# Kernel tuning notes

Measured on AMD Instinct MI355X. Metric: run time of the kernel, lower is better.

The kernel has to match this reference:

```python
"""Hybrid bidirectional encoder trunk: DEPTH layers, each made of three sandwich-normalised sub-layers.

  1. parallel head-group token mixer: one combined input projection whose columns are partitioned
     among (A) windowed grouped-query softmax attention (+-128 tokens, banded 128-blocks, learned
     per-head sink logit, shared T5 relative-position bias), (B) bidirectional chunked gated linear
     attention (GLA, low-rank forget gate, per-head group norm, swish output gate) and (C) a centred
     width-4 depthwise conv followed by a bidirectional Griffin RG-LRU with a GeLU gate branch;
     head-group outputs are concatenated and sent through one output projection.
  2. cross-attention (4 heads) from the sequence into 256 fixed memory tokens.
  3. dense squared-ReLU MLP (hidden 4*D_MODEL).
Inputs : x (BATCH, SEQ, D_MODEL) float32, mem (BATCH, 256, D_MODEL) float32, plus per-layer weights.
Output : (BATCH, SEQ, D_MODEL).
"""
import math
import jax, jax.numpy as jnp
from jax import lax
import numpy as np

D_MODEL = 2048
BATCH = 4
SEQ = 2048
DEPTH = 4

MEM_LEN = 256
A_HEAD_DIM = 128
A_HEADS = D_MODEL // 256
A_KV_HEADS = A_HEADS // 4
A_GROUP = A_HEADS // A_KV_HEADS
WINDOW = 128
BLOCK = 128
N_BUCKETS = 32
MAX_DISTANCE = 128
B_HEADS = D_MODEL // 512
B_KEY_DIM = 64
B_VAL_DIM = 128
GATE_RANK = 16
GATE_TAU = 16.0
GLA_CHUNK = 16
C_WIDTH = D_MODEL // 4
C_BLOCKS = 4
C_BLOCK_DIM = C_WIDTH // C_BLOCKS
CONV_WIDTH = 4
CONV_LEFT = 2
LRU_C = 8.0
X_HEADS = 4
X_HEAD_DIM = D_MODEL // X_HEADS
D_FF = 4 * D_MODEL
EPS = 1e-6
NEG_INF = -1e30

A_Q = A_HEADS * A_HEAD_DIM
A_KV = A_KV_HEADS * A_HEAD_DIM
B_QK = B_HEADS * B_KEY_DIM
B_V = B_HEADS * B_VAL_DIM
SPLIT_SIZES = (A_Q, A_KV, A_KV, B_QK, B_QK, B_V, B_V, GATE_RANK, GATE_RANK, C_WIDTH, C_WIDTH)
D_IN = sum(SPLIT_SIZES)
D_MIX = A_Q + B_V + C_WIDTH


def rmsnorm(x, g):
    xf = x.astype(jnp.float32)
    y = xf * lax.rsqrt(jnp.mean(jnp.square(xf), axis=-1, keepdims=True) + EPS)
    return (y * g.astype(jnp.float32)).astype(x.dtype)


def t5_bucket(rel):
    nb = N_BUCKETS // 2
    max_exact = nb // 2
    ret = jnp.where(rel > 0, nb, 0)
    n = jnp.abs(rel)
    nf = jnp.maximum(n, 1).astype(jnp.float32)
    large = max_exact + (jnp.log(nf / max_exact) / math.log(MAX_DISTANCE / max_exact)
                         * (nb - max_exact)).astype(jnp.int32)
    large = jnp.minimum(large, nb - 1)
    return ret + jnp.where(n < max_exact, n, large)


def windowed_gqa(q, k, v, rel_table, sink):
    bsz, seq = q.shape[:2]
    nblk = seq // BLOCK
    qb = q.reshape(bsz, nblk, BLOCK, A_KV_HEADS, A_GROUP, A_HEAD_DIM)

    def band(t):
        tp = jnp.pad(t, ((0, 0), (BLOCK, BLOCK), (0, 0), (0, 0)))
        tp = tp.reshape(bsz, nblk + 2, BLOCK, A_KV_HEADS, A_HEAD_DIM)
        return jnp.concatenate([tp[:, :-2], tp[:, 1:-1], tp[:, 2:]], axis=2)

    kb, vb = band(k), band(v)
    s = jnp.einsum('bnqhgd,bnkhd->bnhgqk', qb, kb).astype(jnp.float32) * (A_HEAD_DIM ** -0.5)
    qi = jnp.arange(BLOCK)[:, None]
    kj = jnp.arange(3 * BLOCK)[None, :]
    rel = kj - BLOCK - qi
    bias = rel_table.astype(jnp.float32)[t5_bucket(rel)]
    bias = jnp.transpose(bias, (2, 0, 1)).reshape(A_KV_HEADS, A_GROUP, BLOCK, 3 * BLOCK)
    kpos = jnp.arange(nblk)[:, None] * BLOCK + jnp.arange(3 * BLOCK)[None, :] - BLOCK
    valid = (jnp.abs(rel) <= WINDOW)[None] & ((kpos >= 0) & (kpos < seq))[:, None, :]
    s = jnp.where(valid[None, :, None, None], s + bias, NEG_INF)
    sink_col = jnp.broadcast_to(sink.astype(jnp.float32).reshape(A_KV_HEADS, A_GROUP, 1, 1),
                                s.shape[:-1] + (1,))
    p = jax.nn.softmax(jnp.concatenate([s, sink_col], axis=-1), axis=-1)[..., :-1]
    o = jnp.einsum('bnhgqk,bnkhd->bnqhgd', p.astype(v.dtype), vb)
    return o.reshape(bsz, seq, A_Q)


def gla_chunked(q, k, v, log_a, inclusive):
    bsz, nh, seq, dk = q.shape
    dv = v.shape[-1]
    nc = seq // GLA_CHUNK
    q = q.reshape(bsz, nh, nc, GLA_CHUNK, dk)
    k = k.reshape(bsz, nh, nc, GLA_CHUNK, dk)
    log_a = log_a.reshape(bsz, nh, nc, GLA_CHUNK, dk)
    v = v.reshape(bsz, nh, nc, GLA_CHUNK, dv)
    b = jnp.cumsum(log_a, axis=3)
    idx = jnp.arange(GLA_CHUNK)
    mask = (idx[:, None] >= idx[None, :]) if inclusive else (idx[:, None] > idx[None, :])
    m3 = mask[:, :, None]
    diff = b[:, :, :, :, None, :] - b[:, :, :, None, :, :]
    decay = jnp.where(m3, jnp.exp(jnp.where(m3, diff, 0.0)), 0.0)
    attn = jnp.einsum('bhnid,bhnjd,bhnijd->bhnij', q, k, decay)
    o = jnp.einsum('bhnij,bhnjd->bhnid', attn, v)
    b_last = b[:, :, :, -1, :]
    u = jnp.einsum('bhncd,bhnce->bhnde', k * jnp.exp(b_last[:, :, :, None, :] - b), v)

    def step(state, xs):
        dec, un = xs
        return dec[..., None] * state + un, state

    s0 = jnp.zeros((bsz, nh, dk, dv), jnp.float32)
    _, s_prev = lax.scan(step, s0, (jnp.moveaxis(jnp.exp(b_last), 2, 0), jnp.moveaxis(u, 2, 0)))
    s_prev = jnp.moveaxis(s_prev, 0, 2)
    o = o + jnp.einsum('bhncd,bhnde->bhnce', q * jnp.exp(b), s_prev)
    return o.reshape(bsz, nh, seq, dv)


def gla_mixer(q, k, v, g, zf, zb, w2f, b2f, w2b, b2b, gn):
    bsz, seq = q.shape[:2]
    f32 = jnp.float32

    def heads(t, d):
        return t.astype(f32).reshape(bsz, seq, B_HEADS, d).transpose(0, 2, 1, 3)

    qh = heads(q, B_KEY_DIM) * (B_KEY_DIM ** -0.5)
    kh = heads(k, B_KEY_DIM)
    vh = heads(v, B_VAL_DIM)
    la_f = heads(jax.nn.log_sigmoid(zf.astype(f32) @ w2f.astype(f32) + b2f.astype(f32)) / GATE_TAU, B_KEY_DIM)
    la_b = heads(jax.nn.log_sigmoid(zb.astype(f32) @ w2b.astype(f32) + b2b.astype(f32)) / GATE_TAU, B_KEY_DIM)
    o_f = gla_chunked(qh, kh, vh, la_f, True)
    flip = lambda t: jnp.flip(t, axis=2)
    o_b = flip(gla_chunked(flip(qh), flip(kh), flip(vh), flip(la_b), False))
    o = o_f + o_b
    o = o * lax.rsqrt(jnp.mean(jnp.square(o), axis=-1, keepdims=True) + EPS)
    o = o.transpose(0, 2, 1, 3).reshape(bsz, seq, B_V) * gn.astype(f32)
    return (o * jax.nn.silu(g.astype(f32))).astype(q.dtype)


def linear_scan(a, u, reverse):
    def combine(l, r):
        return (l[0] * r[0], r[0] * l[1] + r[1])
    _, h = lax.associative_scan(combine, (a, u), reverse=reverse, axis=1)
    return h


def rglru_mixer(xc, y, conv_w, conv_b, w_a, b_a, w_x, b_x, lam):
    bsz, seq, _ = xc.shape
    f32 = jnp.float32
    xp = jnp.pad(xc, ((0, 0), (CONV_LEFT, CONV_WIDTH - 1 - CONV_LEFT), (0, 0)))
    xconv = sum(xp[:, j:j + seq] * conv_w[j] for j in range(CONV_WIDTH)) + conv_b
    xf = xconv.astype(f32)
    xblk = xf.reshape(bsz, seq, C_BLOCKS, C_BLOCK_DIM)
    r = jax.nn.sigmoid(jnp.einsum('btgi,sgij->sbtgj', xblk, w_a.astype(f32)).reshape(2, bsz, seq, C_WIDTH)
                       + b_a.astype(f32)[:, None, None])
    i = jax.nn.sigmoid(jnp.einsum('btgi,sgij->sbtgj', xblk, w_x.astype(f32)).reshape(2, bsz, seq, C_WIDTH)
                       + b_x.astype(f32)[:, None, None])
    log_a = -LRU_C * r * jax.nn.softplus(-lam.astype(f32))[:, None, None]
    a = jnp.exp(log_a)
    u = jnp.sqrt(-jnp.expm1(2.0 * log_a)) * (i * xf[None])
    h = linear_scan(a[0], u[0], False) + linear_scan(a[1], u[1], True)
    return (h * jax.nn.gelu(y.astype(f32))).astype(xc.dtype)


def cross_attention(xn, memn, wq, wk, wv, wo):
    bsz, seq, _ = xn.shape
    mlen = memn.shape[1]
    q = (xn @ wq).reshape(bsz, seq, X_HEADS, X_HEAD_DIM)
    k = (memn @ wk).reshape(bsz, mlen, X_HEADS, X_HEAD_DIM)
    v = (memn @ wv).reshape(bsz, mlen, X_HEADS, X_HEAD_DIM)
    s = jnp.einsum('bthd,bmhd->bhtm', q, k).astype(jnp.float32) * (X_HEAD_DIM ** -0.5)
    p = jax.nn.softmax(s, axis=-1)
    o = jnp.einsum('bhtm,bmhd->bthd', p.astype(v.dtype), v).reshape(bsz, seq, D_MODEL)
    return o @ wo


def setup_inputs(seed: int = 0) -> dict:
    key = jax.random.key(seed)
    ks = jax.random.split(key, 32)
    f32 = jnp.float32
    L = DEPTH

    def nrm(k, shape, scale):
        return jax.random.normal(k, shape, f32) * scale

    def gain(k, shape):
        return 1.0 + 0.05 * jax.random.normal(k, shape, f32)

    a_init = jax.random.uniform(ks[17], (L, 2, C_WIDTH), f32, 0.9, 0.999) ** (1.0 / LRU_C)
    lru_lambda = jnp.log(a_init) - jnp.log1p(-a_init)
    return {
        'x': nrm(ks[0], (BATCH, SEQ, D_MODEL), 1.0),
        'mem': nrm(ks[1], (BATCH, MEM_LEN, D_MODEL), 1.0),
        'rel_bias': nrm(ks[2], (N_BUCKETS, A_HEADS), 0.5),
        'w_in': nrm(ks[3], (L, D_MODEL, D_IN), D_MODEL ** -0.5),
        'w_out': nrm(ks[4], (L, D_MIX, D_MODEL), D_MIX ** -0.5),
        'attn_sink': nrm(ks[5], (L, A_HEADS), 0.5),
        'gla_w2_f': nrm(ks[6], (L, GATE_RANK, B_QK), GATE_RANK ** -0.5),
        'gla_b2_f': nrm(ks[7], (L, B_QK), 0.1),
        'gla_w2_b': nrm(ks[8], (L, GATE_RANK, B_QK), GATE_RANK ** -0.5),
        'gla_b2_b': nrm(ks[9], (L, B_QK), 0.1),
        'gla_norm': gain(ks[10], (L, B_V)),
        'conv_w': nrm(ks[11], (L, CONV_WIDTH, C_WIDTH), CONV_WIDTH ** -0.5),
        'conv_b': nrm(ks[12], (L, C_WIDTH), 0.02),
        'lru_wa': nrm(ks[13], (L, 2, C_BLOCKS, C_BLOCK_DIM, C_BLOCK_DIM), C_BLOCK_DIM ** -0.5),
        'lru_ba': nrm(ks[14], (L, 2, C_WIDTH), 0.1),
        'lru_wx': nrm(ks[15], (L, 2, C_BLOCKS, C_BLOCK_DIM, C_BLOCK_DIM), C_BLOCK_DIM ** -0.5),
        'lru_bx': nrm(ks[16], (L, 2, C_WIDTH), 0.1),
        'lru_lambda': lru_lambda,
        'xq': nrm(ks[18], (L, D_MODEL, D_MODEL), D_MODEL ** -0.5),
        'xk': nrm(ks[19], (L, D_MODEL, D_MODEL), D_MODEL ** -0.5),
        'xv': nrm(ks[20], (L, D_MODEL, D_MODEL), D_MODEL ** -0.5),
        'xo': nrm(ks[21], (L, D_MODEL, D_MODEL), D_MODEL ** -0.5),
        'w_up': nrm(ks[22], (L, D_MODEL, D_FF), D_MODEL ** -0.5),
        'w_down': nrm(ks[23], (L, D_FF, D_MODEL), D_FF ** -0.5),
        'norm_mix_pre': gain(ks[24], (L, D_MODEL)),
        'norm_mix_post': gain(ks[25], (L, D_MODEL)),
        'norm_mem': gain(ks[26], (L, D_MODEL)),
        'norm_x_pre': gain(ks[27], (L, D_MODEL)),
        'norm_x_post': gain(ks[28], (L, D_MODEL)),
        'norm_ff_pre': gain(ks[29], (L, D_MODEL)),
        'norm_ff_post': gain(ks[30], (L, D_MODEL)),
    }


def reference(x, mem, rel_bias, w_in, w_out, attn_sink, gla_w2_f, gla_b2_f, gla_w2_b, gla_b2_b,
              gla_norm, conv_w, conv_b, lru_wa, lru_ba, lru_wx, lru_bx, lru_lambda,
              xq, xk, xv, xo, w_up, w_down, norm_mix_pre, norm_mix_post, norm_mem,
              norm_x_pre, norm_x_post, norm_ff_pre, norm_ff_post):
    bsz, seq, _ = x.shape
    offsets = np.cumsum(SPLIT_SIZES)[:-1].tolist()
    for l in range(DEPTH):
        h = rmsnorm(x, norm_mix_pre[l])
        aq, ak, av, bq, bk, bv, bg, zf, zb, cx, cy = jnp.split(h @ w_in[l], offsets, axis=-1)
        oa = windowed_gqa(aq.reshape(bsz, seq, A_HEADS, A_HEAD_DIM),
                          ak.reshape(bsz, seq, A_KV_HEADS, A_HEAD_DIM),
                          av.reshape(bsz, seq, A_KV_HEADS, A_HEAD_DIM),
                          rel_bias, attn_sink[l])
        ob = gla_mixer(bq, bk, bv, bg, zf, zb, gla_w2_f[l], gla_b2_f[l], gla_w2_b[l], gla_b2_b[l], gla_norm[l])
        oc = rglru_mixer(cx, cy, conv_w[l], conv_b[l], lru_wa[l], lru_ba[l], lru_wx[l], lru_bx[l], lru_lambda[l])
        mixed = jnp.concatenate([oa, ob.astype(oa.dtype), oc.astype(oa.dtype)], axis=-1) @ w_out[l]
        x = x + rmsnorm(mixed, norm_mix_post[l])
        h = rmsnorm(x, norm_x_pre[l])
        memn = rmsnorm(mem, norm_mem[l])
        x = x + rmsnorm(cross_attention(h, memn, xq[l], xk[l], xv[l], xo[l]), norm_x_post[l])
        h = rmsnorm(x, norm_ff_pre[l])
        ff = jnp.square(jax.nn.relu(h @ w_up[l])) @ w_down[l]
        x = x + rmsnorm(ff, norm_ff_post[l])
    return x
```

## Files before the change

kernel.hip:

```cpp
#include <hip/hip_runtime.h>
#include <cstdint>
#include <cstdio>

namespace pg8 {
#define PG8_LAS __attribute__((address_space(3)))
typedef unsigned short bf16_t;
typedef short bf16x8 __attribute__((ext_vector_type(8)));
typedef float f32x4 __attribute__((ext_vector_type(4)));
typedef unsigned u32x4 __attribute__((ext_vector_type(4)));
constexpr int BM = 256, BK = 64, HALF = 128, HTB = HALF * BK * 2  , STAGE_BYTES = 8 * HTB, NXCD = 8, WGM = 8;

__host__ __device__ __forceinline__ int lds_byte(int r, int c) { const int st = (r >> 4) * 2 + (c >> 5), rr = r & 15, cc = c & 31, ob = rr * 64 + cc * 2; return st * 1024 + (ob ^ (((ob >> 9) & 1) << 5)); }
__host__ __device__ __forceinline__ void stage_rc(int b, int& R, int& C) { const int st = b / 1024, sb = b % 1024, swz = sb ^ (((sb >> 9) & 1) << 5); R = (st >> 1) * 16 + swz / 64; C = (st & 1) * 32 + (swz % 64) / 2; }
__host__ __device__ __forceinline__ int perm32(int rho) { const int n = rho >> 4, i = rho & 15; return 8 * (i >> 2) + 4 * n + (i & 3); }

struct Unit { int pm, pn, om, on, kind; };
struct Gemm { const bf16_t* A; const bf16_t* Bt; int M, N, K; };

struct StaticOrder {
    int nM, nN, nwg, G, c;
    __host__ __device__ void init(int M, int N, int G_, int c_) { nM = M / BM; nN = N / BM; nwg = nM * nN; G = G_; c = c_; }
    __host__ __device__ bool next(int i, Unit& u) const {
        const long L = (long)i * G + c; if (L >= nwg) return false;
        int wgid = (int)L; { const int q = nwg / NXCD, r = nwg % NXCD, xcd = wgid % NXCD, off = wgid / NXCD; wgid = (xcd < r ? xcd * (q + 1) : r * (q + 1) + (xcd - r) * q) + off; }
        const int nig = WGM * nN, gid = wgid / nig, fm = gid * WGM, gsz = (nM - fm) < WGM ? (nM - fm) : WGM;
        u.pm = fm + ((wgid % nig) % gsz); u.pn = (wgid % nig) / gsz; u.om = u.pm; u.on = u.pn; u.kind = 0; return true;
    }
    __device__ __forceinline__ void a_ready(const Unit&) const {}
    __device__ __forceinline__ void done(const Unit&) const {}
};
struct KvOrder {
    int G, c, NL, l0, memn_p0, memn_ps, xk_p0, xv_p0, w_ps;
    __host__ __device__ bool next(int i, Unit& u) const {
        const long L = (long)i * G + c; if (L >= (long)NL * 64) return false;
        const int l = (int)L / 64, r = (int)L % 64;
        if (r < 32) { const int pm = r & 3, pn = r >> 2; u.kind = 0; u.pm = memn_p0 + l * memn_ps + pm; u.pn = xk_p0 + l * w_ps + pn; u.om = (l0 + l) * 4 + pm; u.on = pn; }
        else { const int q = r - 32, pm = q & 7, pn = q >> 3; u.kind = 1; u.pm = xv_p0 + l * w_ps + pm; u.pn = memn_p0 + l * memn_ps + pn; u.om = (l0 + l) * 8 + pm; u.on = pn; }
        return true;
    }
    __device__ __forceinline__ void a_ready(const Unit&) const {}
    __device__ __forceinline__ void done(const Unit&) const {}
};

__device__ __forceinline__ unsigned cvt_pk_bf16(float lo, float hi) { unsigned r; asm volatile("v_cvt_pk_bf16_f32 %0, %1, %2" : "=v"(r) : "v"(lo), "v"(hi)); return r; }

template <int ACT  > struct EpiBf16 {
    static constexpr bool PERM = true, AFTER_DRAIN = false;
    bf16_t* O; int ldc; bf16_t* O1; int ldc1;
    __device__ __forceinline__ void operator()(const f32x4 (&acc)[2][2][4][2], const Unit& u, int wr, int wc, int fr, int fq) const {
        bf16_t* base = u.kind ? O1 : O; const int ld = u.kind ? ldc1 : ldc;
        const int row0 = u.om * BM + wr * 64 + fr, col0 = u.on * BM + wc * 32 + 8 * fq;
#pragma unroll
        for (int ai = 0; ai < 2; ++ai)
#pragma unroll
            for (int m = 0; m < 4; ++m) { bf16_t* rowp = base + (size_t)(row0 + ai * HALF + m * 16) * ld + col0;
#pragma unroll
                for (int bj = 0; bj < 2; ++bj) { f32x4 v0 = acc[ai][bj][m][0], v1 = acc[ai][bj][m][1];
                    if (ACT == 1) {
#pragma unroll
                        for (int j = 0; j < 4; ++j) { const float a = fmaxf(v0[j], 0.f), b = fmaxf(v1[j], 0.f); v0[j] = a * a; v1[j] = b * b; } }
                    u32x4 w; w.x = cvt_pk_bf16(v0[0], v0[1]); w.y = cvt_pk_bf16(v0[2], v0[3]); w.z = cvt_pk_bf16(v1[0], v1[1]); w.w = cvt_pk_bf16(v1[2], v1[3]);
                    *(u32x4*)(rowp + bj * HALF) = w; } }
    }
};
struct EpiF32 {
    static constexpr bool PERM = false, AFTER_DRAIN = false;
    float* C; int ldc;
    __device__ __forceinline__ void operator()(const f32x4 (&acc)[2][2][4][2], const Unit& u, int wr, int wc, int fr, int fq) const {
        const int row0 = u.om * BM + wr * 64 + fr, col0 = u.on * BM + wc * 32 + 4 * fq;
#pragma unroll
        for (int ai = 0; ai < 2; ++ai)
#pragma unroll
            for (int m = 0; m < 4; ++m) { float* rowp = C + (size_t)(row0 + ai * HALF + m * 16) * ldc + col0;
#pragma unroll
                for (int bj = 0; bj < 2; ++bj)
#pragma unroll
                    for (int n = 0; n < 2; ++n) *(f32x4*)(rowp + bj * HALF + n * 16) = acc[ai][bj][m][n]; }
    }
};

template <class Epi, class Sched, bool ALIGN_EPI = false, bool SP2 = false>
__device__ __forceinline__ void gemm_phase(PG8_LAS unsigned char* lds, const Gemm g, const Sched& S, const Epi& E) {
    int tid_ = threadIdx.x; asm volatile("" : "+v"(tid_));
    const int tid = tid_, wid = __builtin_amdgcn_readfirstlane(tid >> 6), lane = tid & 63, wr = wid >> 2, wc = wid & 3, fr = lane & 15, fq = lane >> 4;
    const int K = g.K, nt = K / BK;
    unsigned voffA[2], voffB[2];
#pragma unroll
    for (int i = 0; i < 2; ++i) { int R, C; stage_rc(tid * 16 + i * 8192, R, C); const int Rb = Epi::PERM ? ((R & ~31) + perm32(R & 31)) : R;
        voffA[i] = (unsigned)(R * K + C) * 2u; voffB[i] = (unsigned)(Rb * K + C) * 2u; }
    const size_t kstep = (size_t)(BK * 2);
    const size_t hstep = (size_t)HALF * K * 2;
    const size_t tstep = 2 * hstep;
    const unsigned ldsw = (unsigned)wid * 1024u;
    const int aoff = lds_byte(wr * 64 + fr, fq * 8), boff = lds_byte(wc * 32 + fr, fq * 8);
#define PG8_SA(b, h) (((b) * 2 + (h)) * HTB)
#define PG8_SB(b, h) ((4 + (b) * 2 + (h)) * HTB)
#define PG8_STAGE(bufoff, gbase, voff) do { _Pragma("unroll") for (int _i = 0; _i < 2; ++_i) \
        __builtin_amdgcn_global_load_lds((const unsigned*)((const char*)(gbase) + (voff)[_i]), (PG8_LAS unsigned*)(lds + (bufoff) + ldsw + _i * 8192), 16, 0, 0); } while (0)
#define PG8_LDA(dst, b, h) do { _Pragma("unroll") for (int m = 0; m < 4; ++m) _Pragma("unroll") for (int k = 0; k < 2; ++k) dst[m][k] = *(const PG8_LAS bf16x8*)(lds + PG8_SA(b, h) + aoff + m * 2048 + k * 1024); } while (0)
#define PG8_LDB(dst, b, h) do { _Pragma("unroll") for (int n = 0; n < 2; ++n) _Pragma("unroll") for (int k = 0; k < 2; ++k) dst[n][k] = *(const PG8_LAS bf16x8*)(lds + PG8_SB(b, h) + boff + n * 2048 + k * 1024); } while (0)
#define PG8_MMA(ai, bj, At, Bt) do { __builtin_amdgcn_s_setprio(1); _Pragma("unroll") for (int m = 0; m < 4; ++m) _Pragma("unroll") for (int n = 0; n < 2; ++n) _Pragma("unroll") for (int k = 0; k < 2; ++k) \
        acc[ai][bj][m][n] = __builtin_amdgcn_mfma_f32_16x16x32_bf16(Bt[n][k], At[m][k], acc[ai][bj][m][n], 0, 0, 0); __builtin_amdgcn_s_setprio(0); } while (0)
#define PG8_WAIT_V(n) asm volatile("s_waitcnt vmcnt(" #n ")" ::: "memory")
#define PG8_WAIT_L(n) asm volatile("s_waitcnt lgkmcnt(" #n ")" ::: "memory")
#define PG8_BAR __builtin_amdgcn_s_barrier()
#define PG8_SCHED __builtin_amdgcn_sched_barrier(0)
    Unit cur, nxt; int ui = 0;
    if (!S.next(0, cur)) return;
    f32x4 acc[2][2][4][2];
#pragma unroll
    for (int a = 0; a < 2; ++a)
#pragma unroll
        for (int b = 0; b < 2; ++b)
#pragma unroll
            for (int m = 0; m < 4; ++m)
#pragma unroll
                for (int n = 0; n < 2; ++n) acc[a][b][m][n] = (f32x4){0.f, 0.f, 0.f, 0.f};
    bf16x8 At[4][2], B0[2][2], B1[2][2];
    const char* cA = (const char*)g.A + (size_t)cur.pm * tstep; const char* cB = (const char*)g.Bt + (size_t)cur.pn * tstep;
    S.a_ready(cur);
    if constexpr (SP2) {
        PG8_STAGE(PG8_SB(0, 0), cB, voffB); PG8_STAGE(PG8_SB(0, 1), cB + hstep, voffB); PG8_STAGE(PG8_SA(0, 0), cA, voffA); PG8_STAGE(PG8_SA(0, 1), cA + hstep, voffA);
        if (wr == 1) PG8_BAR;
        PG8_WAIT_V(2); PG8_BAR;
        PG8_STAGE(PG8_SB(1, 0), cB + kstep, voffB); PG8_STAGE(PG8_SA(1, 0), cA + kstep, voffA); PG8_STAGE(PG8_SB(1, 1), cB + hstep + kstep, voffB);
        PG8_WAIT_V(6); PG8_BAR;
    } else {
        PG8_STAGE(PG8_SB(0, 0), cB, voffB); PG8_STAGE(PG8_SA(0, 0), cA, voffA); PG8_STAGE(PG8_SB(0, 1), cB + hstep, voffB); PG8_STAGE(PG8_SA(0, 1), cA + hstep, voffA);
        if (wr == 1) PG8_BAR;
        PG8_WAIT_V(4); PG8_BAR;
        PG8_STAGE(PG8_SB(1, 0), cB + kstep, voffB); PG8_STAGE(PG8_SA(1, 0), cA + kstep, voffA); PG8_STAGE(PG8_SB(1, 1), cB + hstep + kstep, voffB);
        PG8_WAIT_V(6); PG8_BAR;
    }
    for (;;) {
        const bool has_next = S.next(ui + 1, nxt);
        const char* nA = has_next ? (const char*)g.A + (size_t)nxt.pm * tstep : cA; const char* nB = has_next ? (const char*)g.Bt + (size_t)nxt.pn * tstep : cB;
        for (int t = 0; t < nt; t += 2) {
            const bool last = (t == nt - 2);
            const char* a1 = cA + (size_t)(t + 1) * kstep;
            const char* a2 = last ? nA : cA + (size_t)(t + 2) * kstep; const char* b2 = last ? nB : cB + (size_t)(t + 2) * kstep;
            const char* a3 = a2 + kstep; const char* b3 = b2 + kstep;
            if (last && has_next) S.a_ready(nxt);
            if constexpr (SP2) {
            PG8_LDB(B0, 0, 0); PG8_LDB(B1, 0, 1); PG8_SCHED; PG8_LDA(At, 0, 0); PG8_STAGE(PG8_SA(1, 1), a1 + hstep, voffA);
            PG8_WAIT_V(8); PG8_WAIT_L(0); PG8_BAR; PG8_MMA(0, 0, At, B0); PG8_MMA(0, 1, At, B1); PG8_BAR; PG8_SCHED;
            PG8_LDA(At, 0, 1); PG8_STAGE(PG8_SB(0, 0), b2, voffB); PG8_STAGE(PG8_SB(0, 1), b2 + hstep, voffB); PG8_STAGE(PG8_SA(0, 0), a2, voffA);
            PG8_WAIT_V(8); PG8_WAIT_L(0); PG8_BAR; PG8_MMA(1, 0, At, B0); PG8_MMA(1, 1, At, B1); PG8_BAR; PG8_SCHED;
            PG8_LDB(B0, 1, 0); PG8_LDB(B1, 1, 1); PG8_SCHED; PG8_LDA(At, 1, 0); PG8_STAGE(PG8_SA(0, 1), a2 + hstep, voffA);
            PG8_WAIT_V(8); PG8_WAIT_L(0); PG8_BAR; PG8_MMA(0, 0, At, B0); PG8_MMA(0, 1, At, B1); PG8_BAR; PG8_SCHED;
            PG8_LDA(At, 1, 1); PG8_STAGE(PG8_SB(1, 0), b3, voffB); PG8_STAGE(PG8_SB(1, 1), b3 + hstep, voffB); PG8_STAGE(PG8_SA(1, 0), a3, voffA);
            PG8_WAIT_V(8); PG8_WAIT_L(0); PG8_BAR; PG8_MMA(1, 0, At, B0); PG8_MMA(1, 1, At, B1); PG8_BAR; PG8_SCHED;
            } else {
            PG8_LDB(B0, 0, 0); PG8_SCHED; PG8_LDA(At, 0, 0); PG8_STAGE(PG8_SA(1, 1), a1 + hstep, voffA);
            PG8_WAIT_L(8); PG8_BAR; PG8_WAIT_L(0); PG8_MMA(0, 0, At, B0); PG8_BAR; PG8_SCHED;
            PG8_LDB(B1, 0, 1); PG8_STAGE(PG8_SB(0, 0), b2, voffB);
            PG8_BAR; PG8_WAIT_L(0); PG8_MMA(0, 1, At, B1); PG8_BAR;
            PG8_LDA(At, 0, 1); PG8_STAGE(PG8_SA(0, 0), a2, voffA);
            PG8_BAR; PG8_WAIT_L(0); PG8_MMA(1, 0, At, B0); PG8_BAR; PG8_SCHED;
            PG8_STAGE(PG8_SB(0, 1), b2 + hstep, voffB);
            PG8_WAIT_V(6); PG8_BAR; PG8_MMA(1, 1, At, B1); PG8_BAR;
            PG8_LDB(B0, 1, 0); PG8_SCHED; PG8_LDA(At, 1, 0); PG8_STAGE(PG8_SA(0, 1), a2 + hstep, voffA);
            PG8_WAIT_L(8); PG8_BAR; PG8_WAIT_L(0); PG8_MMA(0, 0, At, B0); PG8_BAR; PG8_SCHED;
            PG8_LDB(B1, 1, 1); PG8_STAGE(PG8_SB(1, 0), b3, voffB);
            PG8_BAR; PG8_WAIT_L(0); PG8_MMA(0, 1, At, B1); PG8_BAR;
            PG8_LDA(At, 1, 1); PG8_STAGE(PG8_SA(1, 0), a3, voffA);
            PG8_BAR; PG8_WAIT_L(0); PG8_MMA(1, 0, At, B0); PG8_BAR; PG8_SCHED;
            PG8_STAGE(PG8_SB(1, 1), b3 + hstep, voffB);
            PG8_WAIT_V(6); PG8_BAR; PG8_MMA(1, 1, At, B1); PG8_BAR;
            }
        }
        if constexpr (ALIGN_EPI) { if (wr == 0) PG8_BAR; }
        if constexpr (!Epi::AFTER_DRAIN) { E(acc, cur, wr, wc, fr, fq); S.done(cur); }
        if (!has_next) break;
#pragma unroll
        for (int a = 0; a < 2; ++a)
#pragma unroll
            for (int b = 0; b < 2; ++b)
#pragma unroll
                for (int m = 0; m < 4; ++m)
#pragma unroll
                    for (int n = 0; n < 2; ++n) acc[a][b][m][n] = (f32x4){0.f, 0.f, 0.f, 0.f};
        cur = nxt; cA = nA; cB = nB; ++ui;
        if constexpr (ALIGN_EPI) { if (wr == 1) PG8_BAR; }
    }
    PG8_WAIT_V(0);
    if constexpr (!ALIGN_EPI) { if (wr == 0) PG8_BAR; }
    PG8_BAR;
    if constexpr (Epi::AFTER_DRAIN) { E.fused(acc, cur, wr, wc, fr, fq, lds, wid, lane); S.done(cur); }
#undef PG8_SA
#undef PG8_SB
#undef PG8_STAGE
#undef PG8_LDA
#undef PG8_LDB
#undef PG8_MMA
#undef PG8_WAIT_V
#undef PG8_WAIT_L
#undef PG8_BAR
#undef PG8_SCHED
}
}

constexpr int D = 2048, BATCH = 4, SEQ = 2048, DEPTH = 4, M = BATCH * SEQ, MEM_LEN = 256, MM = BATCH * MEM_LEN;
constexpr int DIN = 4128, DFF = 8192;
constexpr int O_AQ = 0, O_AK = 1024, O_AV = 1280, O_BQ = 1536, O_BK = 1792, O_BV = 2048, O_BG = 2560, O_ZF = 3072, O_ZB = 3088, O_CX = 3104, O_CY = 3616;
constexpr int NPB = 4096;
constexpr int PB_CX = 3072, PB_CY = 3584;
constexpr float EPS = 1e-6f;
constexpr int NWAVES = 8, NTHREADS = 512;

#ifndef NWL
#define NWL 4
#endif
constexpr size_t MiB = 1u << 20;
constexpr size_t WS_CTL = 0, CTL_ZERO_BYTES = 1 * MiB;
constexpr size_t WS_W = 1 * MiB, WL_BYTES = 121 * MiB;
constexpr size_t WL_IN = 0, WL_OUT = 16 * MiB, WL_XQ = 24 * MiB, WL_XK = 32 * MiB, WL_XV = 40 * MiB, WL_XO = 48 * MiB, WL_UP = 56 * MiB, WL_DOWN = 88 * MiB, WL_Z = 120 * MiB, WL_LRUG = 120 * MiB + 256 * 1024;
constexpr size_t WS_XN = WS_W + NWL * WL_BYTES;
constexpr size_t WS_MEMN = WS_XN + 32 * MiB;
constexpr size_t WS_KX = WS_MEMN + 16 * MiB;
constexpr size_t WS_VT = WS_KX + 16 * MiB;
constexpr size_t WS_Y = WS_VT + 16 * MiB;
constexpr size_t WS_Z = WS_Y + 64 * MiB;
constexpr size_t WS_BIG = WS_Z + 1 * MiB;
constexpr size_t WS_PB = WS_BIG;
constexpr size_t WS_MIX = WS_BIG + 64 * MiB;
constexpr size_t WS_GLAU = WS_BIG + 96 * MiB;
constexpr size_t WS_MISC = WS_BIG + 128 * MiB;
constexpr size_t WS_H = WS_BIG;
constexpr size_t WS_Q = WS_BIG, WS_O = WS_BIG + 32 * MiB;
constexpr size_t WS_END = WS_BIG + 136 * MiB;
constexpr int CW_TMO = 0, CW_BAR = 4096;

constexpr int RING_OFF = 0, RING_BYTES = 131072, SCR_BYTES = 143360;
constexpr int LDSCTL_OFF = SCR_BYTES, MISC_OFF = LDSCTL_OFF + 320;
constexpr int LDS_BYTES = 147456;

#define GAS __attribute__((address_space(1)))
#define LAS __attribute__((address_space(3)))
typedef unsigned short bf16;
typedef unsigned v4u __attribute__((ext_vector_type(4)));
typedef unsigned v2u __attribute__((ext_vector_type(2)));
typedef float f32x4 __attribute__((ext_vector_type(4)));
typedef short bf16x8 __attribute__((ext_vector_type(8)));
typedef short s16x4 __attribute__((ext_vector_type(4)));
#define LDS_WAIT() asm volatile("s_waitcnt lgkmcnt(0)" ::: "memory")
#define VM_WAIT() asm volatile("s_waitcnt vmcnt(0)" ::: "memory")
__device__ __forceinline__ unsigned f2bf(float f) { unsigned u = __builtin_bit_cast(unsigned, f); return (u + 0x7fffu + ((u >> 16) & 1u)) >> 16; }
__device__ __forceinline__ unsigned pk2(float lo, float hi) { return f2bf(lo) | (f2bf(hi) << 16); }
__device__ __forceinline__ float bf2f(unsigned short b) { return __builtin_bit_cast(float, (unsigned)b << 16); }
__device__ __forceinline__ float wave_sum(float v) {
#pragma unroll
    for (int o = 1; o < 64; o <<= 1) v += __shfl_xor(v, o);
    return v;
}
__device__ __forceinline__ float wave_max(float v) {
#pragma unroll
    for (int o = 1; o < 64; o <<= 1) v = fmaxf(v, __shfl_xor(v, o));
    return v;
}
__device__ __forceinline__ float sigmoidf_(float x) { return 1.f / (1.f + expf(-x)); }
__device__ __forceinline__ float softplusf_(float x) { return fmaxf(x, 0.f) + log1pf(expf(-fabsf(x))); }
__device__ __forceinline__ float gelu_tanh(float x) { return 0.5f * x * (1.f + tanhf(0.7978845608028654f * (x + 0.044715f * x * x * x))); }
__device__ __forceinline__ int t5_bucket(int rel) {
    const int ret = rel > 0 ? 16 : 0; const int n = rel < 0 ? -rel : rel;
    if (n < 8) return ret + n;
    int k = 0; while (k < 7 && (64 << (k + 1)) <= n * n) ++k;
    return ret + 8 + k;
}

struct Frame {
    LAS unsigned char* lds;
    int tid, lane, wave, G, bx;
};

__device__ __forceinline__ void p0_transpose_item(const float* W, int K, int N, int c0, bf16* WT, int r0, int nblk, LAS float* scr, int item, int lane) {
    const int kb = item / nblk, nb = item % nblk, k0 = 64 * kb, n0 = 32 * nb;
#pragma unroll 8
    for (int i = 0; i < 32; ++i) { const int kk = 2 * i + (lane >> 5); scr[kk * 33 + (lane & 31)] = W[(size_t)(k0 + kk) * N + c0 + n0 + (lane & 31)]; }
    LDS_WAIT(); asm volatile("" ::: "memory");
    const int c = lane & 7;
#pragma unroll
    for (int j = 0; j < 4; ++j) { const int n = (lane >> 3) + 8 * j; const LAS float* s = scr + (8 * c) * 33 + n;
        v4u o; o.x = pk2(s[0 * 33], s[1 * 33]); o.y = pk2(s[2 * 33], s[3 * 33]); o.z = pk2(s[4 * 33], s[5 * 33]); o.w = pk2(s[6 * 33], s[7 * 33]);
        *(GAS v4u*)(WT + (size_t)(r0 + n0 + n) * K + k0 + 8 * c) = o; }
    LDS_WAIT(); asm volatile("" ::: "memory");
}
struct ConvSeg { const float* W; int K, N, c0, ncols; bf16* WT; int r0; };
__device__ __forceinline__ int seg_items(const ConvSeg& s) { return (s.K / 64) * (s.ncols / 32); }

__device__ __forceinline__ void norm_row(int lane, const float* src, const float* g, bf16* xn, float* copy_dst) {
    const GAS f32x4* xr = (const GAS f32x4*)src + lane; const GAS f32x4* gr = (const GAS f32x4*)g + lane;
    f32x4 v[8]; float s = 0.f;
#pragma unroll
    for (int j = 0; j < 8; ++j) { v[j] = xr[64 * j]; s += (v[j].x * v[j].x + v[j].y * v[j].y) + (v[j].z * v[j].z + v[j].w * v[j].w); }
    const float r = rsqrtf(wave_sum(s) * (1.f / D) + EPS);
    GAS v2u* o8 = (GAS v2u*)xn + lane;
#pragma unroll
    for (int j = 0; j < 8; ++j) { const f32x4 gg = gr[64 * j]; v2u w; w.x = pk2(v[j].x * r * gg.x, v[j].y * r * gg.y); w.y = pk2(v[j].z * r * gg.z, v[j].w * r * gg.w); o8[64 * j] = w;
        if (copy_dst) ((GAS f32x4*)copy_dst + lane)[64 * j] = v[j]; }
}
__device__ __forceinline__ void resid_norm_row(int lane, float* x, const float* y, const float* g1, const float* g2, bf16* xn) {
    const GAS f32x4* yr = (const GAS f32x4*)y + lane; GAS f32x4* xr = (GAS f32x4*)x + lane;
    const GAS f32x4* g1r = (const GAS f32x4*)g1 + lane;
    f32x4 v[8]; float s = 0.f;
#pragma unroll
    for (int j = 0; j < 8; ++j) { v[j] = yr[64 * j]; s += (v[j].x * v[j].x + v[j].y * v[j].y) + (v[j].z * v[j].z + v[j].w * v[j].w); }
    const float r = rsqrtf(wave_sum(s) * (1.f / D) + EPS);
    float s2 = 0.f;
#pragma unroll
    for (int j = 0; j < 8; ++j) { const f32x4 gg = g1r[64 * j]; const f32x4 xo = xr[64 * j];
        v[j].x = xo.x + v[j].x * r * gg.x; v[j].y = xo.y + v[j].y * r * gg.y; v[j].z = xo.z + v[j].z * r * gg.z; v[j].w = xo.w + v[j].w * r * gg.w;
        xr[64 * j] = v[j]; s2 += (v[j].x * v[j].x + v[j].y * v[j].y) + (v[j].z * v[j].z + v[j].w * v[j].w); }
    if (g2) {
        const float r2 = rsqrtf(wave_sum(s2) * (1.f / D) + EPS);
        const GAS f32x4* g2r = (const GAS f32x4*)g2 + lane; GAS v2u* o8 = (GAS v2u*)xn + lane;
#pragma unroll
        for (int j = 0; j < 8; ++j) { const f32x4 gg = g2r[64 * j]; v2u w; w.x = pk2(v[j].x * r2 * gg.x, v[j].y * r2 * gg.y); w.y = pk2(v[j].z * r2 * gg.z, v[j].w * r2 * gg.w); o8[64 * j] = w; }
    }
}
__device__ __forceinline__ void zgemm(const Frame& F, const bf16* XN, const bf16* WZ, float* Z) {
    const int lane = F.lane, g = lane >> 4, c = lane & 15;
    for (int tile = F.wave * F.G + F.bx; tile < (M / 16) * 2; tile += NWAVES * F.G) {
        const int rt = tile >> 1, ct = tile & 1;
        const bf16* ap = XN + (size_t)(rt * 16 + c) * D + g * 8;
        const bf16* bp = WZ + (size_t)(ct * 16 + c) * D + g * 8;
        f32x4 acc = {0.f, 0.f, 0.f, 0.f};
#pragma unroll 8
        for (int ks = 0; ks < D / 32; ++ks) { const bf16x8 a = *(const GAS bf16x8*)(ap + ks * 32); const bf16x8 b = *(const GAS bf16x8*)(bp + ks * 32); acc = __builtin_amdgcn_mfma_f32_16x16x32_bf16(a, b, acc, 0, 0, 0); }
#pragma unroll
        for (int r = 0; r < 4; ++r) Z[(size_t)(rt * 16 + 4 * g + r) * 32 + ct * 16 + c] = acc[r];
    }
}

#define XB_TMO      128
#define XB_XCNT(j)  (256  + 64 * (j))
#define XB_XSUB(j)  (1280 + 64 * (j))
#define XB_XGEN(j)  (2304 + 64 * (j))
#define XB_TOP      3328
#define XB_TOPGEN   3392
#define XCD_BAR_WORDS 3456
#define XB_SPIN_CAP (1u << 18)
#define LAS __attribute__((address_space(3)))

__device__ __forceinline__ unsigned xb_ld(unsigned* p)              { return __hip_atomic_load(p, __ATOMIC_RELAXED, __HIP_MEMORY_SCOPE_AGENT); }
__device__ __forceinline__ unsigned xb_add(unsigned* p, unsigned v) { return __hip_atomic_fetch_add(p, v, __ATOMIC_RELAXED, __HIP_MEMORY_SCOPE_AGENT); }
__device__ __forceinline__ unsigned xb_xcc_id() { return (unsigned)__builtin_amdgcn_s_getreg((3 << 11) | 20) & 0xFu; }
#define XB_SPIN(cond, bar) do { unsigned _sp = 0; while (cond) { __builtin_amdgcn_s_sleep(1); \
    if ((++_sp & 255u) == 0u) { if (xb_ld(&(bar)[XB_TMO])) break; if (_sp > XB_SPIN_CAP) { atomicAdd(&(bar)[XB_TMO], 1u); break; } } } } while (0)

struct XcdBarrier {
    unsigned* bar; unsigned x;
    volatile LAS unsigned* st;
};

__device__ __forceinline__ XcdBarrier xcd_barrier_post(unsigned* bar, volatile LAS unsigned* st) {
    XcdBarrier b; b.bar = bar; b.x = xb_xcc_id(); b.st = st;
    if (threadIdx.x == 0) (void)xb_add(&bar[XB_XCNT(b.x)], 1u);
    return b;
}
__device__ __forceinline__ void xcd_barrier_complete(unsigned* bar, unsigned x, unsigned& nloc, unsigned& nx) {
    const unsigned G = gridDim.x * gridDim.y * gridDim.z;
    unsigned sum, cnt, mine, sp = 0u;
    for (;;) {
        sum = 0u; cnt = 0u; mine = 0u;
#pragma unroll
        for (unsigned j = 0; j < 16; ++j) { const unsigned c = xb_ld(&bar[XB_XCNT(j)]); sum += c; cnt += (c > 0u) ? 1u : 0u; mine = (j == x) ? c : mine; }
        if (sum == G) break;
        __builtin_amdgcn_s_sleep(1);
        if ((++sp & 255u) == 0u) { if (xb_ld(&bar[XB_TMO])) break; if (sp > XB_SPIN_CAP) { atomicAdd(&bar[XB_TMO], 1u); break; } }
    }
    nloc = mine > 0u ? mine : 1u; nx = cnt > 0u ? cnt : 1u;
}

__device__ __forceinline__ void xcd_barrier(const XcdBarrier& b) {
    asm volatile("s_waitcnt vmcnt(0)" ::: "memory");
    __syncthreads();
    if (threadIdx.x == 0) {
        unsigned* bar = b.bar;
        __builtin_amdgcn_s_waitcnt(0);
        unsigned nloc = b.st[0], nx = b.st[1];
        if (nloc == 0u) { xcd_barrier_complete(bar, b.x, nloc, nx); b.st[0] = nloc; b.st[1] = nx; }
        const unsigned old = xb_add(&bar[XB_XSUB(b.x)], 1u);
        const unsigned gen = old / nloc;
        if (old + 1u == (gen + 1u) * nloc) {
            __builtin_amdgcn_fence(__ATOMIC_RELEASE, "agent");
            asm volatile("s_waitcnt vmcnt(0)" ::: "memory");
            const unsigned og = xb_add(&bar[XB_TOP], 1u);
            const unsigned tg = og / nx;
            if (og + 1u == (tg + 1u) * nx) xb_add(&bar[XB_TOPGEN], 1u);
            else XB_SPIN(xb_ld(&bar[XB_TOPGEN]) == tg, bar);
            __builtin_amdgcn_fence(__ATOMIC_ACQUIRE, "agent");
            xb_add(&bar[XB_XGEN(b.x)], 1u);
            asm volatile("s_waitcnt vmcnt(0)" ::: "memory");
        } else {
            XB_SPIN(xb_ld(&bar[XB_XGEN(b.x)]) == gen, bar);
            __builtin_amdgcn_fence(__ATOMIC_ACQUIRE, "agent");
            asm volatile("s_waitcnt vmcnt(0)" ::: "memory");
        }
    }
    __syncthreads();
}
constexpr size_t MISC_DEC = 3 * MiB;
constexpr int GL_Z = 0, GL_TF = 8192, GL_TB = 10240, GL_VI = 12288, GL_A = 29696, GL_B = 38912, GL_P = 48128, GL_SI = 57344, GL_OF = 74752;
__device__ __forceinline__ bf16x8 tr_frag(LAS unsigned char* p, int stride4) {
    const s16x4 lo = __builtin_amdgcn_ds_read_tr16_b64_v4i16((LAS s16x4*)p);
    const s16x4 hi = __builtin_amdgcn_ds_read_tr16_b64_v4i16((LAS s16x4*)(p + stride4));
    return __builtin_shufflevector(lo, hi, 0, 1, 2, 3, 4, 5, 6, 7);
}
__device__ __forceinline__ void gla_gates(const Frame& F, const float* __restrict__ Zrow, const float* __restrict__ w2f, const float* __restrict__ b2f, const float* __restrict__ w2b, const float* __restrict__ b2b,
                                          int h, float (&cf)[8], float (&cb)[8], float& totf, float& totb) {
    LAS float* ZS = (LAS float*)(F.lds + GL_Z); LAS float* TF = (LAS float*)(F.lds + GL_TF); LAS float* TB = (LAS float*)(F.lds + GL_TB);
    const int tid = F.tid, k = tid & 63, tg = F.wave;
    ((LAS f32x4*)ZS)[tid] = ((const GAS f32x4*)Zrow)[tid];
    float wf[16], wb[16];
#pragma unroll
    for (int r = 0; r < 16; ++r) { wf[r] = w2f[r * 256 + h * 64 + k]; wb[r] = w2b[r * 256 + h * 64 + k]; }
    const float bfv = b2f[h * 64 + k], bbv = b2b[h * 64 + k];
    __syncthreads();
#pragma unroll
    for (int i = 0; i < 8; ++i) { const int t = tg * 8 + i; float af = bfv, ab = bbv;
#pragma unroll
        for (int r = 0; r < 16; ++r) { af += ZS[t * 32 + r] * wf[r]; ab += ZS[t * 32 + 16 + r] * wb[r]; }
        cf[i] = -softplusf_(-af) * 0.0625f; cb[i] = -softplusf_(-ab) * 0.0625f; }
#pragma unroll
    for (int i = 1; i < 8; ++i) cf[i] += cf[i - 1];
#pragma unroll
    for (int i = 6; i >= 0; --i) cb[i] += cb[i + 1];
    TF[tg * 64 + k] = cf[7]; TB[tg * 64 + k] = cb[0];
    __syncthreads();
    float ef = 0.f, eb = 0.f; totf = 0.f; totb = 0.f;
#pragma unroll
    for (int g2 = 0; g2 < 8; ++g2) { const float a = TF[g2 * 64 + k], bq = TB[g2 * 64 + k]; totf += a; totb += bq; ef += (g2 < tg) ? a : 0.f; eb += (g2 > tg) ? bq : 0.f; }
#pragma unroll
    for (int i = 0; i < 8; ++i) { cf[i] += ef; cb[i] += eb; }
}
__device__ __forceinline__ void gla_stage_v(const Frame& F, const bf16* __restrict__ PB, size_t m0, int h) {
    LAS unsigned char* VI = F.lds + GL_VI;
#pragma unroll
    for (int i = 0; i < 2; ++i) { const int ch = F.tid + NTHREADS * i, row = ch >> 4, col = ch & 15;
        *(LAS v4u*)(VI + row * 272 + col * 16) = *(const GAS v4u*)(PB + (m0 + row) * NPB + O_BV + h * 128 + col * 8); }
}
__device__ __forceinline__ void gla_u_phase(const Frame& F, const bf16* __restrict__ PB, const float* __restrict__ Z, const float* __restrict__ w2f, const float* __restrict__ b2f,
                                            const float* __restrict__ w2b, const float* __restrict__ b2b, float* __restrict__ U, float* __restrict__ DEC) {
    const int tid = F.tid, lane = F.lane, g = lane >> 4, c = lane & 15, w = F.wave, k = tid & 63, tg = F.wave;
    LAS unsigned char* VI = F.lds + GL_VI;
    for (int unit = F.bx; unit < BATCH * 4 * 32; unit += F.G) {
        const int b = unit >> 7, h = (unit >> 5) & 3, n = unit & 31;
        const size_t m0 = (size_t)b * SEQ + n * 64;
        __syncthreads();
        float cf[8], cb[8], totf, totb;
        gla_gates(F, Z + m0 * 32, w2f, b2f, w2b, b2b, h, cf, cb, totf, totb);
#pragma unroll
        for (int i = 0; i < 8; ++i) { const int t = tg * 8 + i; const float kk = bf2f(PB[(m0 + t) * NPB + O_BK + h * 64 + k]);
            *(LAS unsigned short*)(F.lds + GL_A + t * 144 + k * 2) = (unsigned short)f2bf(kk * __expf(totf - cf[i]));
            *(LAS unsigned short*)(F.lds + GL_B + t * 144 + k * 2) = (unsigned short)f2bf(kk * __expf(totb - cb[i])); }
        const size_t ub = (size_t)(b * 4 + h) * 32 + n;
        if (tg == 0) { DEC[ub * 64 + k] = __expf(totf); DEC[(ub + 512) * 64 + k] = __expf(totb); }
        gla_stage_v(F, PB, m0, h);
        __syncthreads();
        bf16x8 vf[2];
#pragma unroll
        for (int ts = 0; ts < 2; ++ts) vf[ts] = tr_frag(VI + (32 * ts + 8 * g + (c >> 2)) * 272 + (16 * w + 4 * (c & 3)) * 2, 4 * 272);
#pragma unroll
        for (int d = 0; d < 2; ++d) {
            LAS unsigned char* KS = F.lds + (d ? GL_B : GL_A);
            float* Ud = U + (ub + (size_t)d * 512) * 8192;
#pragma unroll
            for (int kt = 0; kt < 4; ++kt) {
                f32x4 acc = {0.f, 0.f, 0.f, 0.f};
#pragma unroll
                for (int ts = 0; ts < 2; ++ts) { const bf16x8 af = tr_frag(KS + (32 * ts + 8 * g + (c >> 2)) * 144 + (16 * kt + 4 * (c & 3)) * 2, 4 * 144);
                    acc = __builtin_amdgcn_mfma_f32_16x16x32_bf16(af, vf[ts], acc, 0, 0, 0); }
#pragma unroll
                for (int r = 0; r < 4; ++r) Ud[(16 * kt + 4 * g + r) * 128 + 16 * w + c] = acc[r];
            }
        }
    }
}
__device__ __forceinline__ void gla_state_phase(const Frame& F, float* __restrict__ U, const float* __restrict__ DEC) {
    const int id = F.bx * NTHREADS + F.tid;
    if (id < 32 * 64 * 32) {
        const int seq = id >> 11, k = (id >> 5) & 63, e4 = id & 31, d = seq >> 4;
        const int bh = seq & 15;
        f32x4 S = {0.f, 0.f, 0.f, 0.f};
#pragma unroll 4
        for (int st = 0; st < 32; ++st) { const int n = d ? 31 - st : st; const size_t idx = (size_t)d * 512 + bh * 32 + n;
            GAS f32x4* p = (GAS f32x4*)(U + idx * 8192 + k * 128) + e4; const float dec = DEC[idx * 64 + k];
            const f32x4 u = *p; *p = S; S = S * dec + u; }
    }
}
__device__ __forceinline__ void gla_o_phase(const Frame& F, const bf16* __restrict__ PB, const float* __restrict__ Z, const float* __restrict__ w2f, const float* __restrict__ b2f,
                                            const float* __restrict__ w2b, const float* __restrict__ b2b, const float* __restrict__ U, const float* __restrict__ gn, bf16* __restrict__ MIX) {
    const int tid = F.tid, lane = F.lane, g = lane >> 4, c = lane & 15, w = F.wave, k = tid & 63, tg = F.wave;
    LAS unsigned char* VI = F.lds + GL_VI; LAS unsigned char* QI = F.lds + GL_A; LAS unsigned char* KI = F.lds + GL_B; LAS unsigned char* PI = F.lds + GL_P; LAS unsigned char* SI = F.lds + GL_SI;
    LAS float* OF = (LAS float*)(F.lds + GL_OF);
    for (int unit = F.bx; unit < BATCH * 4 * 32; unit += F.G) {
        const int b = unit >> 7, h = (unit >> 5) & 3, n = unit & 31;
        const size_t m0 = (size_t)b * SEQ + n * 64;
        __syncthreads();
        float cf[8], cb[8], totf, totb;
        gla_gates(F, Z + m0 * 32, w2f, b2f, w2b, b2b, h, cf, cb, totf, totb);
        float qv[8], kv[8];
#pragma unroll
        for (int i = 0; i < 8; ++i) { const int t = tg * 8 + i; qv[i] = bf2f(PB[(m0 + t) * NPB + O_BQ + h * 64 + k]) * 0.125f; kv[i] = bf2f(PB[(m0 + t) * NPB + O_BK + h * 64 + k]); }
        gla_stage_v(F, PB, m0, h);
        const size_t ub = (size_t)(b * 4 + h) * 32 + n;
        f32x4 acc[4];
#pragma unroll
        for (int tt = 0; tt < 4; ++tt) acc[tt] = (f32x4){0.f, 0.f, 0.f, 0.f};
#pragma unroll
        for (int d = 0; d < 2; ++d) {
            __syncthreads();
#pragma unroll
            for (int i = 0; i < 8; ++i) { const int t = tg * 8 + i; const float cc = d ? cb[i] : cf[i];
                *(LAS unsigned short*)(QI + t * 144 + k * 2) = (unsigned short)f2bf(qv[i] * __expf(cc));
                *(LAS unsigned short*)(KI + t * 144 + k * 2) = (unsigned short)f2bf(kv[i] * __expf(-cc)); }
            {   const float* Sd = U + (ub + (size_t)d * 512) * 8192; const int row = tid >> 3, c16 = (tid & 7) * 16;
                const GAS f32x4* sp = (const GAS f32x4*)(Sd + row * 128 + c16);
                const f32x4 s0 = sp[0], s1 = sp[1], s2 = sp[2], s3 = sp[3];
                v4u o0, o1; o0.x = pk2(s0.x, s0.y); o0.y = pk2(s0.z, s0.w); o0.z = pk2(s1.x, s1.y); o0.w = pk2(s1.z, s1.w); o1.x = pk2(s2.x, s2.y); o1.y = pk2(s2.z, s2.w); o1.z = pk2(s3.x, s3.y); o1.w = pk2(s3.z, s3.w);
                *(LAS v4u*)(SI + row * 272 + c16 * 2) = o0; *(LAS v4u*)(SI + row * 272 + c16 * 2 + 16) = o1; }
            __syncthreads();
#pragma unroll
            for (int q2 = 0; q2 < 2; ++q2) {
                const int id = 2 * w + q2, tt = id >> 2, jt = id & 3;
                f32x4 p = {0.f, 0.f, 0.f, 0.f};
#pragma unroll
                for (int ks = 0; ks < 2; ++ks) { const bf16x8 a = *(const LAS bf16x8*)(QI + (16 * tt + c) * 144 + ks * 64 + g * 16), bb = *(const LAS bf16x8*)(KI + (16 * jt + c) * 144 + ks * 64 + g * 16);
                    p = __builtin_amdgcn_mfma_f32_16x16x32_bf16(a, bb, p, 0, 0, 0); }
#pragma unroll
                for (int r = 0; r < 4; ++r) { const int t = 16 * tt + 4 * g + r, j = 16 * jt + c; const bool keep = d ? (j > t) : (j <= t);
                    *(LAS unsigned short*)(PI + t * 144 + j * 2) = (unsigned short)f2bf(keep ? p[r] : 0.f); }
            }
            __syncthreads();
            bf16x8 vf[2], sf[2];
#pragma unroll
            for (int s2 = 0; s2 < 2; ++s2) { vf[s2] = tr_frag(VI + (32 * s2 + 8 * g + (c >> 2)) * 272 + (16 * w + 4 * (c & 3)) * 2, 4 * 272);
                sf[s2] = tr_frag(SI + (32 * s2 + 8 * g + (c >> 2)) * 272 + (16 * w + 4 * (c & 3)) * 2, 4 * 272); }
#pragma unroll
            for (int tt = 0; tt < 4; ++tt)
#pragma unroll
                for (int s2 = 0; s2 < 2; ++s2) { const bf16x8 pa = *(const LAS bf16x8*)(PI + (16 * tt + c) * 144 + s2 * 64 + g * 16), qa = *(const LAS bf16x8*)(QI + (16 * tt + c) * 144 + s2 * 64 + g * 16);
                    acc[tt] = __builtin_amdgcn_mfma_f32_16x16x32_bf16(pa, vf[s2], acc[tt], 0, 0, 0);
                    acc[tt] = __builtin_amdgcn_mfma_f32_16x16x32_bf16(qa, sf[s2], acc[tt], 0, 0, 0); }
        }
#pragma unroll
        for (int tt = 0; tt < 4; ++tt)
#pragma unroll
            for (int r = 0; r < 4; ++r) OF[(16 * tt + 4 * g + r) * 132 + 16 * w + c] = acc[tt][r];
        __syncthreads();
        {   const int t = tid >> 3, c16 = (tid & 7) * 16;
            float o[16]; float ss = 0.f;
#pragma unroll
            for (int e = 0; e < 16; ++e) { o[e] = OF[t * 132 + c16 + e]; ss += o[e] * o[e]; }
            ss += __shfl_xor(ss, 1); ss += __shfl_xor(ss, 2); ss += __shfl_xor(ss, 4);
            const float rs = rsqrtf(ss * (1.f / 128.f) + EPS);
            const v4u g0 = *(const GAS v4u*)(PB + (m0 + t) * NPB + O_BG + h * 128 + c16), g1 = *(const GAS v4u*)(PB + (m0 + t) * NPB + O_BG + h * 128 + c16 + 8);
            const unsigned gg[8] = {g0.x, g0.y, g0.z, g0.w, g1.x, g1.y, g1.z, g1.w};
            unsigned oo[8];
#pragma unroll
            for (int e = 0; e < 8; ++e) { const float ga = bf2f((unsigned short)(gg[e] & 0xffffu)), gb = bf2f((unsigned short)(gg[e] >> 16));
                oo[e] = pk2(o[2 * e] * rs * gn[h * 128 + c16 + 2 * e] * (ga * sigmoidf_(ga)), o[2 * e + 1] * rs * gn[h * 128 + c16 + 2 * e + 1] * (gb * sigmoidf_(gb))); }
            v4u o0, o1; o0.x = oo[0]; o0.y = oo[1]; o0.z = oo[2]; o0.w = oo[3]; o1.x = oo[4]; o1.y = oo[5]; o1.z = oo[6]; o1.w = oo[7];
            *(GAS v4u*)(MIX + (m0 + t) * D + 1024 + h * 128 + c16) = o0; *(GAS v4u*)(MIX + (m0 + t) * D + 1024 + h * 128 + c16 + 8) = o1;
        }
    }
}
constexpr int LRU_LD = 132;
constexpr size_t MISC_CAR_A = 0, MISC_CAR_H = 1 * MiB, MISC_CIN = 2 * MiB;
template <bool FINAL>
__device__ __forceinline__ void lru_phase(const Frame& F, const bf16* __restrict__ PB, const bf16* __restrict__ LRUG, const float* __restrict__ cw, const float* __restrict__ cb,
                                          const float* __restrict__ ba, const float* __restrict__ bx, const float* __restrict__ lam, float* __restrict__ CAR_A, float* __restrict__ CAR_H,
                                          const float* __restrict__ CIN, bf16* __restrict__ MIX) {
    LAS float* XF = (LAS float*)(F.lds);
    LAS float* AS = (LAS float*)(F.lds + 33792);
    LAS float* US = (LAS float*)(F.lds + 2 * 33792);
    LAS unsigned char* XB = F.lds + 3 * 33792;
    const int tid = F.tid, lane = F.lane, g4 = lane >> 4, c = lane & 15, w = F.wave;
    for (int unit = F.bx; unit < BATCH * 32 * 4; unit += F.G) {
        const int b = unit >> 7, n = (unit >> 2) & 31, g = unit & 3, t0 = n * 64;
        __syncthreads();
        {
            const int ch2 = tid & 63, tb = (tid >> 6) * 8, ch = g * 128 + 2 * ch2;
            float w0[4], w1[4];
#pragma unroll
            for (int j = 0; j < 4; ++j) { w0[j] = cw[j * 512 + ch]; w1[j] = cw[j * 512 + ch + 1]; }
            const float b0 = cb[ch], b1 = cb[ch + 1];
            float x0[11], x1[11];
#pragma unroll
            for (int i = 0; i < 11; ++i) { const int t = t0 + tb - 2 + i; unsigned v = 0u; if (t >= 0 && t < SEQ) v = *(const GAS unsigned*)(PB + (size_t)(b * SEQ + t) * NPB + PB_CX + ch);
                x0[i] = bf2f((unsigned short)(v & 0xffffu)); x1[i] = bf2f((unsigned short)(v >> 16)); }
#pragma unroll
            for (int r = 0; r < 8; ++r) { float y0 = b0, y1 = b1;
#pragma unroll
                for (int j = 0; j < 4; ++j) { y0 += x0[r + j] * w0[j]; y1 += x1[r + j] * w1[j]; }
                XF[(tb + r) * LRU_LD + 2 * ch2] = y0; XF[(tb + r) * LRU_LD + 2 * ch2 + 1] = y1;
                *(LAS unsigned*)(XB + (tb + r) * 272 + ch2 * 4) = pk2(y0, y1); }
        }
        __syncthreads();
#pragma unroll
        for (int s = 0; s < 2; ++s) {
            {
                const int j = 16 * w + c, chj = g * 128 + j;
                const bf16* wap = LRUG + ((size_t)((s * 2 + 0) * 4 + g) * 128 + j) * 128 + g4 * 8;
                const bf16* wxp = LRUG + ((size_t)((s * 2 + 1) * 4 + g) * 128 + j) * 128 + g4 * 8;
                bf16x8 waf[4], wxf[4];
#pragma unroll
                for (int ks = 0; ks < 4; ++ks) { waf[ks] = *(const GAS bf16x8*)(wap + ks * 32); wxf[ks] = *(const GAS bf16x8*)(wxp + ks * 32); }
                const float bav = ba[s * 512 + chj], bxv = bx[s * 512 + chj], sp = softplusf_(-lam[s * 512 + chj]);
                LAS float* U = s == 0 ? US : XF;
#pragma unroll
                for (int tt = 0; tt < 4; ++tt) {
                    f32x4 ga = {0.f, 0.f, 0.f, 0.f}, gx = {0.f, 0.f, 0.f, 0.f};
#pragma unroll
                    for (int ks = 0; ks < 4; ++ks) { const bf16x8 xf = *(const LAS bf16x8*)(XB + (16 * tt + c) * 272 + ks * 64 + g4 * 16);
                        ga = __builtin_amdgcn_mfma_f32_16x16x32_bf16(xf, waf[ks], ga, 0, 0, 0); gx = __builtin_amdgcn_mfma_f32_16x16x32_bf16(xf, wxf[ks], gx, 0, 0, 0); }
#pragma unroll
                    for (int r = 0; r < 4; ++r) { const int t = 16 * tt + 4 * g4 + r;
                        const float rg = sigmoidf_(ga[r] + bav), ig = sigmoidf_(gx[r] + bxv);
                        const float la = -8.f * rg * sp, a = __expf(la);
                        const float xv = XF[t * LRU_LD + j];
                        AS[t * LRU_LD + j] = a; U[t * LRU_LD + j] = sqrtf(-expm1f(2.f * la)) * (ig * xv); }
                }
            }
            __syncthreads();
            if (tid < 128) {
                LAS float* U = s == 0 ? US : XF;
                const size_t ci = ((size_t)((s * BATCH + b) * 32 + n)) * 512 + g * 128 + tid;
                float h = FINAL ? CIN[ci] : 0.f, ap = 1.f;
#pragma unroll 8
                for (int st = 0; st < 64; ++st) { const int t = s ? 63 - st : st; const float a = AS[t * LRU_LD + tid], u = U[t * LRU_LD + tid]; h = a * h + u; ap *= a;
                    if (FINAL) { if (s == 0) US[t * LRU_LD + tid] = h; else US[t * LRU_LD + tid] += h; } }
                if (!FINAL) { CAR_A[ci] = ap; CAR_H[ci] = h; }
            }
            __syncthreads();
        }
        if (FINAL) {
            const int t = tid >> 3, c16 = (tid & 7) * 16;
            const size_t m = (size_t)b * SEQ + t0 + t;
            const v4u y0 = *(const GAS v4u*)(PB + m * NPB + PB_CY + g * 128 + c16), y1 = *(const GAS v4u*)(PB + m * NPB + PB_CY + g * 128 + c16 + 8);
            const unsigned yy[8] = {y0.x, y0.y, y0.z, y0.w, y1.x, y1.y, y1.z, y1.w};
            unsigned oo[8];
#pragma unroll
            for (int e = 0; e < 8; ++e) { const float ya = bf2f((unsigned short)(yy[e] & 0xffffu)), yb = bf2f((unsigned short)(yy[e] >> 16));
                oo[e] = pk2(US[t * LRU_LD + c16 + 2 * e] * gelu_tanh(ya), US[t * LRU_LD + c16 + 2 * e + 1] * gelu_tanh(yb)); }
            v4u o0, o1; o0.x = oo[0]; o0.y = oo[1]; o0.z = oo[2]; o0.w = oo[3]; o1.x = oo[4]; o1.y = oo[5]; o1.z = oo[6]; o1.w = oo[7];
            *(GAS v4u*)(MIX + m * D + 1536 + g * 128 + c16) = o0; *(GAS v4u*)(MIX + m * D + 1536 + g * 128 + c16 + 8) = o1;
        }
    }
}
__device__ __forceinline__ void lru_carry_phase(const Frame& F, const float* __restrict__ CAR_A, const float* __restrict__ CAR_H, float* __restrict__ CIN) {
    const int id = F.bx * NTHREADS + F.tid;
    if (id < 2 * BATCH * 512) {
        const int s = id >> 11, b = (id >> 9) & 3, ch = id & 511;
        float h = 0.f;
        for (int st = 0; st < 32; ++st) { const int n = s ? 31 - st : st; const size_t ci = ((size_t)((s * BATCH + b) * 32 + n)) * 512 + ch;
            CIN[ci] = h; h = CAR_A[ci] * h + CAR_H[ci]; }
    }
}
__device__ __forceinline__ void wattn_phase(const Frame& F, const bf16* __restrict__ PB, const float* __restrict__ rel_bias, const float* __restrict__ sink, bf16* __restrict__ MIX) {
    LAS unsigned char* KS = F.lds;
    LAS float* btab = (LAS float*)(F.lds + 400 * 272);
    const int lane = F.lane, g = lane >> 4, c = lane & 15, w = F.wave, tid = F.tid;
    for (int unit = F.bx; unit < BATCH * 8 * (SEQ / 128); unit += F.G) {
        const int b = unit >> 7, hq = (unit >> 4) & 7, qb = unit & 15, hkv = hq >> 2;
        const int q0 = qb * 128;
        __syncthreads();
        for (int ch = tid; ch < 400 * 16; ch += NTHREADS) { const int i = ch >> 4, col = ch & 15; int j = q0 - 128 + i; j = j < 0 ? 0 : (j > SEQ - 1 ? SEQ - 1 : j);
            const v4u v = *(const GAS v4u*)(PB + (size_t)(b * SEQ + j) * NPB + O_AK + hkv * 128 + col * 8);
            *(LAS v4u*)(KS + i * 272 + col * 16) = v; }
        if (tid < 304) { const int rel = tid - 143; btab[tid] = (rel >= -128 && rel <= 128) ? rel_bias[t5_bucket(rel) * 8 + hq] : 0.f; }
        __syncthreads();
        f32x4 S[18];
#pragma unroll
        for (int kt = 0; kt < 18; ++kt) S[kt] = (f32x4){0.f, 0.f, 0.f, 0.f};
        const bf16* qrow = PB + (size_t)(b * SEQ + q0 + 16 * w + c) * NPB + O_AQ + hq * 128 + g * 8;
#pragma unroll
        for (int ks = 0; ks < 4; ++ks) {
            const bf16x8 qf = *(const GAS bf16x8*)(qrow + ks * 32);
#pragma unroll
            for (int kt = 0; kt < 18; ++kt) { const bf16x8 kf = *(const LAS bf16x8*)(KS + (16 * w + 16 * kt + c) * 272 + ks * 64 + g * 16); S[kt] = __builtin_amdgcn_mfma_f32_16x16x32_bf16(kf, qf, S[kt], 0, 0, 0);
                if (kt == 8 || kt == 17) __builtin_amdgcn_sched_barrier(0); }
        }
        const float snk = sink[hq];
        float mx = snk;
#pragma unroll
        for (int kt = 0; kt < 18; ++kt)
#pragma unroll
            for (int r = 0; r < 4; ++r) {
                const int rel = 16 * kt + 4 * g + r - 128 - c;
                const int j = q0 + 16 * w + c + rel;
                const bool ok = (rel >= -128) && (rel <= 128) && (j >= 0) && (j < SEQ);
                const float bias = btab[(4 * g - c + 15) + 16 * kt + r];
                const float s = ok ? S[kt][r] * 0.08838834764831845f + bias : -1e30f;
                S[kt][r] = s; mx = fmaxf(mx, s);
                if (r == 3 && (kt & 1)) __builtin_amdgcn_sched_barrier(0);
            }
        mx = fmaxf(mx, __shfl_xor(mx, 16)); mx = fmaxf(mx, __shfl_xor(mx, 32));
        float sum = 0.f;
#pragma unroll
        for (int kt = 0; kt < 18; ++kt)
#pragma unroll
            for (int r = 0; r < 4; ++r) { const float p = (S[kt][r] > -1e29f) ? __builtin_amdgcn_exp2f((S[kt][r] - mx) * 1.4426950408889634f) : 0.f; S[kt][r] = p; sum += p; }
        sum += __shfl_xor(sum, 16); sum += __shfl_xor(sum, 32);
        sum += __builtin_amdgcn_exp2f((snk - mx) * 1.4426950408889634f);
        const float inv = 1.f / sum;
        bf16x8 pf[9];
#pragma unroll
        for (int s = 0; s < 9; ++s) { v4u t; t.x = pk2(S[2 * s][0] * inv, S[2 * s][1] * inv); t.y = pk2(S[2 * s][2] * inv, S[2 * s][3] * inv); t.z = pk2(S[2 * s + 1][0] * inv, S[2 * s + 1][1] * inv); t.w = pk2(S[2 * s + 1][2] * inv, S[2 * s + 1][3] * inv);
            pf[s] = __builtin_bit_cast(bf16x8, t); }
        __syncthreads();
        for (int ch = tid; ch < 400 * 16; ch += NTHREADS) { const int i = ch >> 4, col = ch & 15; int j = q0 - 128 + i; j = j < 0 ? 0 : (j > SEQ - 1 ? SEQ - 1 : j);
            const v4u v = *(const GAS v4u*)(PB + (size_t)(b * SEQ + j) * NPB + O_AV + hkv * 128 + col * 8);
            *(LAS v4u*)(KS + i * 272 + col * 16) = v; }
        __syncthreads();
        for (int dt = 0; dt < 8; ++dt) {
            f32x4 acc = {0.f, 0.f, 0.f, 0.f};
#pragma unroll
            for (int s = 0; s < 9; ++s) {
                LAS unsigned char* vp = KS + (16 * w + 32 * s + 4 * g + (c >> 2)) * 272 + (16 * dt + 4 * (c & 3)) * 2;
                const s16x4 lo = __builtin_amdgcn_ds_read_tr16_b64_v4i16((LAS s16x4*)vp);
                const s16x4 hi = __builtin_amdgcn_ds_read_tr16_b64_v4i16((LAS s16x4*)(vp + 16 * 272));
                const bf16x8 vf = __builtin_shufflevector(lo, hi, 0, 1, 2, 3, 4, 5, 6, 7);
                acc = __builtin_amdgcn_mfma_f32_16x16x32_bf16(vf, pf[s], acc, 0, 0, 0);
            }
            v2u o; o.x = pk2(acc[0], acc[1]); o.y = pk2(acc[2], acc[3]);
            *(GAS v2u*)(MIX + (size_t)(b * SEQ + q0 + 16 * w + c) * D + hq * 128 + dt * 16 + 4 * g) = o;
        }
    }
}
__device__ __forceinline__ void xattn_phase(const Frame& F, const bf16* __restrict__ Q, const bf16* __restrict__ KX, const bf16* __restrict__ VT, bf16* __restrict__ O) {
    LAS unsigned char* KS = F.lds;
    const int lane = F.lane, g = lane >> 4, c = lane & 15, w = F.wave, tid = F.tid;
    for (int unit = F.bx; unit < BATCH * 4 * (SEQ / 128); unit += F.G) {
        const int b = unit >> 6, h = (unit >> 4) & 3, qb = unit & 15;
        const int m0 = b * SEQ + qb * 128 + w * 16;
        f32x4 S[16];
#pragma unroll
        for (int kt = 0; kt < 16; ++kt) S[kt] = (f32x4){0.f, 0.f, 0.f, 0.f};
        const bf16* qrow = Q + (size_t)(m0 + c) * D + h * 512 + g * 8;
        for (int dc = 0; dc < 4; ++dc) {
            __syncthreads();
#pragma unroll
            for (int i = 0; i < 8; ++i) { const int row = (tid >> 4) + 32 * i, col = tid & 15;
                const v4u v = *(const GAS v4u*)(KX + (size_t)(b * MEM_LEN + row) * D + h * 512 + dc * 128 + col * 8);
                *(LAS v4u*)(KS + row * 272 + col * 16) = v; }
            __syncthreads();
#pragma unroll
            for (int ks = 0; ks < 4; ++ks) {
                const bf16x8 qf = *(const GAS bf16x8*)(qrow + dc * 128 + ks * 32);
#pragma unroll
                for (int kt = 0; kt < 16; ++kt) { const bf16x8 kf = *(const LAS bf16x8*)(KS + (16 * kt + c) * 272 + ks * 64 + g * 16); S[kt] = __builtin_amdgcn_mfma_f32_16x16x32_bf16(kf, qf, S[kt], 0, 0, 0); }
            }
        }
        float mx = -3.0e38f;
#pragma unroll
        for (int kt = 0; kt < 16; ++kt)
#pragma unroll
            for (int r = 0; r < 4; ++r) mx = fmaxf(mx, S[kt][r]);
        mx = fmaxf(mx, __shfl_xor(mx, 16)); mx = fmaxf(mx, __shfl_xor(mx, 32));
        const float sc2 = 0.044194173824159216f * 1.4426950408889634f;
        float sum = 0.f;
#pragma unroll
        for (int kt = 0; kt < 16; ++kt)
#pragma unroll
            for (int r = 0; r < 4; ++r) { const float p = __builtin_amdgcn_exp2f((S[kt][r] - mx) * sc2); S[kt][r] = p; sum += p; }
        sum += __shfl_xor(sum, 16); sum += __shfl_xor(sum, 32);
        const float inv = 1.f / sum;
        bf16x8 pf[8];
#pragma unroll
        for (int s = 0; s < 8; ++s) { v4u t; t.x = pk2(S[2 * s][0] * inv, S[2 * s][1] * inv); t.y = pk2(S[2 * s][2] * inv, S[2 * s][3] * inv); t.z = pk2(S[2 * s + 1][0] * inv, S[2 * s + 1][1] * inv); t.w = pk2(S[2 * s + 1][2] * inv, S[2 * s + 1][3] * inv);
            pf[s] = __builtin_bit_cast(bf16x8, t); }
        for (int dc = 0; dc < 4; ++dc) {
            __syncthreads();
#pragma unroll
            for (int i = 0; i < 8; ++i) { const int row = (tid >> 5) + 16 * i, col = tid & 31;
                const v4u v = *(const GAS v4u*)(VT + (size_t)(h * 512 + dc * 128 + row) * MM + b * MEM_LEN + col * 8);
                *(LAS v4u*)(KS + row * 528 + col * 16) = v; }
            __syncthreads();
            for (int dt = 0; dt < 8; ++dt) {
                f32x4 acc = {0.f, 0.f, 0.f, 0.f};
#pragma unroll
                for (int s = 0; s < 8; ++s) {
                    const LAS unsigned char* vp = KS + (16 * dt + c) * 528 + 64 * s + 8 * g;
                    const v2u lo = *(const LAS v2u*)vp, hi = *(const LAS v2u*)(vp + 32);
                    v4u t; t.x = lo.x; t.y = lo.y; t.z = hi.x; t.w = hi.y;
                    acc = __builtin_amdgcn_mfma_f32_16x16x32_bf16(__builtin_bit_cast(bf16x8, t), pf[s], acc, 0, 0, 0);
                }
                v2u o; o.x = pk2(acc[0], acc[1]); o.y = pk2(acc[2], acc[3]);
                *(GAS v2u*)(O + (size_t)(m0 + c) * D + h * 512 + dc * 128 + dt * 16 + 4 * g) = o;
            }
        }
    }
}
constexpr int NPL = 15;
enum Phase { PH_CONV = 0, PH_KV, PH_IN, PH_X1, PH_X2, PH_X3, PH_OUT, PH_RN1, PH_Q, PH_XA, PH_O, PH_RN2, PH_UP, PH_DOWN, PH_RN3 };
#define CAS __attribute__((address_space(4)))
struct Args { const float* in[31]; float* out; unsigned char* ws; int ph_lo, ph_hi, li, pad; };

__global__ void __launch_bounds__(NTHREADS, 2) fwd(Args args) {
    extern __shared__ __attribute__((aligned(16))) unsigned char lds[];
    Frame F;
    F.lds = (LAS unsigned char*)lds;
    F.tid = threadIdx.x; F.lane = F.tid & 63; F.wave = __builtin_amdgcn_readfirstlane(F.tid >> 6);
    F.G = gridDim.x; F.bx = blockIdx.x;
    unsigned char* ws = args.ws;
    const int lo = args.ph_lo, hi = args.ph_hi;
    for (int u = F.tid; u < (LDS_BYTES - LDSCTL_OFF) / 4; u += NTHREADS) ((LAS unsigned*)(F.lds + LDSCTL_OFF))[u] = 0u;
    __syncthreads();
    XcdBarrier bar; bar.bar = (unsigned*)(ws + WS_CTL) + CW_BAR; bar.x = 0; bar.st = nullptr;
    const bool one_launch = (hi - lo) > 1;
    if (one_launch) bar = xcd_barrier_post((unsigned*)(ws + WS_CTL) + CW_BAR, (volatile LAS unsigned*)(F.lds + MISC_OFF) + 8);
#define SEAM(k) do { if (one_launch && (k) + 1 < hi) xcd_barrier(bar); } while (0)
#define IN(k) (lo <= (k) && (k) < hi)
#define PHASE_BEGIN() const CAS Args* ka_ = (const CAS Args*)__builtin_amdgcn_kernarg_segment_ptr(); asm volatile("" : "+s"(ka_)); int tz_ = threadIdx.x; asm volatile("" : "+v"(tz_)); F.tid = tz_; F.lane = tz_ & 63; F.wave = __builtin_amdgcn_readfirstlane(tz_ >> 6); const int gw = F.bx * NWAVES + F.wave; (void)gw
    const int NGW = F.G * NWAVES;
    float* X = args.out;
    bf16* XN = (bf16*)(ws + WS_XN);
    float* Y = (float*)(ws + WS_Y);

    for (int l = 0; l < DEPTH; ++l) {
        const int pb = l * NPL;
        unsigned char* wl = ws + WS_W + (size_t)(l % NWL) * WL_BYTES;
        bf16* MEMN = (bf16*)(ws + WS_MEMN) + (size_t)l * MM * D;
        if (IN(pb + PH_CONV)) { PHASE_BEGIN();
            LAS float* scr = (LAS float*)(F.lds + RING_OFF + F.wave * 16384);
            const int lc0 = (NWL == 1) ? l : (l == 0 ? 0 : DEPTH), lc1 = (NWL == 1) ? l + 1 : DEPTH;
            for (int lc = lc0; lc < lc1; ++lc) {
                unsigned char* wb = ws + WS_W + (size_t)(lc % NWL) * WL_BYTES;
                const ConvSeg segs[10] = {
                    {ka_->in[3] + (size_t)lc * D * DIN, D, DIN, 0, 3072, (bf16*)(wb + WL_IN), 0},
                    {ka_->in[3] + (size_t)lc * D * DIN, D, DIN, 3072, 32, (bf16*)(wb + WL_Z), 0},
                    {ka_->in[3] + (size_t)lc * D * DIN, D, DIN, 3104, 1024, (bf16*)(wb + WL_IN), 3072},
                    {ka_->in[4] + (size_t)lc * D * D, D, D, 0, D, (bf16*)(wb + WL_OUT), 0},
                    {ka_->in[18] + (size_t)lc * D * D, D, D, 0, D, (bf16*)(wb + WL_XQ), 0},
                    {ka_->in[19] + (size_t)lc * D * D, D, D, 0, D, (bf16*)(wb + WL_XK), 0},
                    {ka_->in[20] + (size_t)lc * D * D, D, D, 0, D, (bf16*)(wb + WL_XV), 0},
                    {ka_->in[21] + (size_t)lc * D * D, D, D, 0, D, (bf16*)(wb + WL_XO), 0},
                    {ka_->in[22] + (size_t)lc * D * DFF, D, DFF, 0, DFF, (bf16*)(wb + WL_UP), 0},
                    {ka_->in[23] + (size_t)lc * DFF * D, DFF, D, 0, D, (bf16*)(wb + WL_DOWN), 0}};
                int total = 0;
#pragma unroll
                for (int s = 0; s < 10; ++s) total += seg_items(segs[s]);
                for (int it = gw; it < total; it += NGW) {
                    int r = it;
#pragma unroll
                    for (int s = 0; s < 10; ++s) { const int n = seg_items(segs[s]);
                        if (r >= 0 && r < n) p0_transpose_item(segs[s].W, segs[s].K, segs[s].N, segs[s].c0, segs[s].WT, segs[s].r0, segs[s].ncols / 32, scr, r, F.lane);
                        r -= n; }
                }
            }
            for (int lc = lc0; lc < lc1; ++lc) {
                bf16* lg = (bf16*)(ws + WS_W + (size_t)(lc % NWL) * WL_BYTES + WL_LRUG);
                for (int it = gw; it < 16 * 8; it += NGW) { const int mi = it >> 3, gate = mi >> 3, s = (mi >> 2) & 1, gg = mi & 3;
                    p0_transpose_item(ka_->in[gate ? 15 : 13] + ((size_t)lc * 8 + s * 4 + gg) * 16384, 128, 128, 0, lg + (size_t)((s * 2 + gate) * 4 + gg) * 16384, 0, 4, scr, it & 7, F.lane); }
            }
            if (l == 0) for (int m = gw; m < M; m += NGW) norm_row(F.lane, ka_->in[0] + (size_t)m * D, ka_->in[24], XN + (size_t)m * D, X + (size_t)m * D);
            for (int lc = lc0; lc < lc1; ++lc)
                for (int m = gw; m < MM; m += NGW) norm_row(F.lane, ka_->in[1] + (size_t)m * D, ka_->in[26] + (size_t)lc * D, (bf16*)(ws + WS_MEMN) + ((size_t)lc * MM + m) * D, nullptr);
        }
        if (l == 0 || NWL == 1) SEAM(pb + PH_CONV);
        if (IN(pb + PH_KV)) { PHASE_BEGIN();
            const int lc0 = (NWL == 1) ? l : (l == 0 ? 0 : DEPTH), lc1 = (NWL == 1) ? l + 1 : DEPTH;
            if (lc1 > lc0) {
                const bf16* base = (const bf16*)(ws + WS_W);
                pg8::Gemm g{base, base, 0, 0, D};
                pg8::KvOrder S; S.G = F.G; S.c = F.bx; S.NL = lc1 - lc0; S.l0 = lc0;
                S.memn_p0 = (int)((WS_MEMN - WS_W) / MiB) + 4 * lc0; S.memn_ps = 4;
                S.xk_p0 = (int)(((size_t)(lc0 % NWL) * WL_BYTES + WL_XK) / MiB); S.xv_p0 = (int)(((size_t)(lc0 % NWL) * WL_BYTES + WL_XV) / MiB); S.w_ps = (int)(WL_BYTES / MiB);
                pg8::EpiBf16<0> E{(bf16*)(ws + WS_KX), D, (bf16*)(ws + WS_VT), MM};
                pg8::gemm_phase<pg8::EpiBf16<0>, pg8::KvOrder, true, true>(F.lds + RING_OFF, g, S, E);
            }
        }
        if (l == 0 || NWL == 1) SEAM(pb + PH_KV);
        if (IN(pb + PH_IN)) { PHASE_BEGIN();
            pg8::Gemm g{XN, (const bf16*)(wl + WL_IN), M, NPB, D}; pg8::StaticOrder S; S.init(M, NPB, F.G, F.bx);
            pg8::EpiBf16<0> E{(bf16*)(ws + WS_PB), NPB, nullptr, 0};
            pg8::gemm_phase<pg8::EpiBf16<0>, pg8::StaticOrder, true, true>(F.lds + RING_OFF, g, S, E);
            zgemm(F, XN, (const bf16*)(wl + WL_Z), (float*)(ws + WS_Z));
        }
        SEAM(pb + PH_IN);
        if (IN(pb + PH_X1)) { PHASE_BEGIN();
            gla_u_phase(F, (const bf16*)(ws + WS_PB), (const float*)(ws + WS_Z), ka_->in[6] + (size_t)l * 4096, ka_->in[7] + (size_t)l * 256, ka_->in[8] + (size_t)l * 4096, ka_->in[9] + (size_t)l * 256,
                        (float*)(ws + WS_GLAU), (float*)(ws + WS_MISC + MISC_DEC));
            lru_phase<false>(F, (const bf16*)(ws + WS_PB), (const bf16*)(wl + WL_LRUG), ka_->in[11] + (size_t)l * 2048, ka_->in[12] + (size_t)l * 512, ka_->in[14] + (size_t)l * 1024, ka_->in[16] + (size_t)l * 1024, ka_->in[17] + (size_t)l * 1024,
                             (float*)(ws + WS_MISC + MISC_CAR_A), (float*)(ws + WS_MISC + MISC_CAR_H), nullptr, nullptr); }
        SEAM(pb + PH_X1);
        if (IN(pb + PH_X2)) { PHASE_BEGIN();
            gla_state_phase(F, (float*)(ws + WS_GLAU), (const float*)(ws + WS_MISC + MISC_DEC));
            lru_carry_phase(F, (const float*)(ws + WS_MISC + MISC_CAR_A), (const float*)(ws + WS_MISC + MISC_CAR_H), (float*)(ws + WS_MISC + MISC_CIN));
            wattn_phase(F, (const bf16*)(ws + WS_PB), ka_->in[2], ka_->in[5] + l * 8, (bf16*)(ws + WS_MIX)); }
        SEAM(pb + PH_X2);
        if (IN(pb + PH_X3)) { PHASE_BEGIN();
            gla_o_phase(F, (const bf16*)(ws + WS_PB), (const float*)(ws + WS_Z), ka_->in[6] + (size_t)l * 4096, ka_->in[7] + (size_t)l * 256, ka_->in[8] + (size_t)l * 4096, ka_->in[9] + (size_t)l * 256,
                        (const float*)(ws + WS_GLAU), ka_->in[10] + (size_t)l * 512, (bf16*)(ws + WS_MIX));
            lru_phase<true>(F, (const bf16*)(ws + WS_PB), (const bf16*)(wl + WL_LRUG), ka_->in[11] + (size_t)l * 2048, ka_->in[12] + (size_t)l * 512, ka_->in[14] + (size_t)l * 1024, ka_->in[16] + (size_t)l * 1024, ka_->in[17] + (size_t)l * 1024,
                            nullptr, nullptr, (const float*)(ws + WS_MISC + MISC_CIN), (bf16*)(ws + WS_MIX)); }
        SEAM(pb + PH_X3);
        if (IN(pb + PH_OUT)) { PHASE_BEGIN();
            pg8::Gemm g{(const bf16*)(ws + WS_MIX), (const bf16*)(wl + WL_OUT), M, D, D}; pg8::StaticOrder S; S.init(M, D, F.G, F.bx);
            pg8::EpiF32 E{Y, D};
            pg8::gemm_phase<pg8::EpiF32, pg8::StaticOrder, true, true>(F.lds + RING_OFF, g, S, E);
        }
        SEAM(pb + PH_OUT);
        if (IN(pb + PH_RN1)) { PHASE_BEGIN(); for (int m = gw; m < M; m += NGW) resid_norm_row(F.lane, X + (size_t)m * D, Y + (size_t)m * D, ka_->in[25] + (size_t)l * D, ka_->in[27] + (size_t)l * D, XN + (size_t)m * D); }
        SEAM(pb + PH_RN1);
        if (IN(pb + PH_Q)) { PHASE_BEGIN();
            pg8::Gemm g{XN, (const bf16*)(wl + WL_XQ), M, D, D}; pg8::StaticOrder S; S.init(M, D, F.G, F.bx);
            pg8::EpiBf16<0> E{(bf16*)(ws + WS_Q), D, nullptr, 0};
            pg8::gemm_phase<pg8::EpiBf16<0>, pg8::StaticOrder, true, true>(F.lds + RING_OFF, g, S, E);
        }
        SEAM(pb + PH_Q);
        if (IN(pb + PH_XA)) { PHASE_BEGIN(); xattn_phase(F, (const bf16*)(ws + WS_Q), (const bf16*)(ws + WS_KX) + (size_t)l * MM * D, (const bf16*)(ws + WS_VT) + (size_t)l * D * MM, (bf16*)(ws + WS_O)); }
        SEAM(pb + PH_XA);
        if (IN(pb + PH_O)) { PHASE_BEGIN();
            pg8::Gemm g{(const bf16*)(ws + WS_O), (const bf16*)(wl + WL_XO), M, D, D}; pg8::StaticOrder S; S.init(M, D, F.G, F.bx);
            pg8::EpiF32 E{Y, D};
            pg8::gemm_phase<pg8::EpiF32, pg8::StaticOrder, true, true>(F.lds + RING_OFF, g, S, E);
        }
        SEAM(pb + PH_O);
        if (IN(pb + PH_RN2)) { PHASE_BEGIN(); for (int m = gw; m < M; m += NGW) resid_norm_row(F.lane, X + (size_t)m * D, Y + (size_t)m * D, ka_->in[28] + (size_t)l * D, ka_->in[29] + (size_t)l * D, XN + (size_t)m * D); }
        SEAM(pb + PH_RN2);
        if (IN(pb + PH_UP)) { PHASE_BEGIN();
            pg8::Gemm g{XN, (const bf16*)(wl + WL_UP), M, DFF, D}; pg8::StaticOrder S; S.init(M, DFF, F.G, F.bx);
            pg8::EpiBf16<1> E{(bf16*)(ws + WS_H), DFF, nullptr, 0};
            pg8::gemm_phase<pg8::EpiBf16<1>, pg8::StaticOrder, true, true>(F.lds + RING_OFF, g, S, E);
        }
        SEAM(pb + PH_UP);
        if (IN(pb + PH_DOWN)) { PHASE_BEGIN();
            pg8::Gemm g{(const bf16*)(ws + WS_H), (const bf16*)(wl + WL_DOWN), M, D, DFF}; pg8::StaticOrder S; S.init(M, D, F.G, F.bx);
            pg8::EpiF32 E{Y, D};
            pg8::gemm_phase<pg8::EpiF32, pg8::StaticOrder, true, true>(F.lds + RING_OFF, g, S, E);
        }
        SEAM(pb + PH_DOWN);
        if (IN(pb + PH_RN3)) { PHASE_BEGIN(); for (int m = gw; m < M; m += NGW) resid_norm_row(F.lane, X + (size_t)m * D, Y + (size_t)m * D, ka_->in[30] + (size_t)l * D, (l + 1 < DEPTH) ? ka_->in[24] + (size_t)(l + 1) * D : nullptr, XN + (size_t)m * D); }
        SEAM(pb + PH_RN3);
    }
#undef IN
#undef SEAM
}
extern "C" void kernel_launch(void* const* d_in, const int* in_sizes, int n_in, void* d_out, int out_size, void* d_ws, size_t ws_size, hipStream_t stream) {
    static int grid = 0;
    if (grid == 0) {
        int dev = 0, cus = 0;
        if (n_in != 31 || out_size != M * D || ws_size < WS_END) { fprintf(stderr, "kernel_launch: built for 31 inputs, %d outputs, >= %zu bytes of workspace; got %d, %d, %zu\n", M * D, (size_t)WS_END, n_in, out_size, ws_size); grid = -1; return; }
        if (hipGetDevice(&dev) != hipSuccess || hipDeviceGetAttribute(&cus, hipDeviceAttributeMultiprocessorCount, dev) != hipSuccess) { fprintf(stderr, "kernel_launch: device query failed\n"); grid = -1; return; }
        if (hipFuncSetAttribute((const void*)fwd, hipFuncAttributeMaxDynamicSharedMemorySize, LDS_BYTES) != hipSuccess) { fprintf(stderr, "kernel_launch: hipFuncSetAttribute failed\n"); grid = -1; return; }
        int per_cu = 0;
        if (hipOccupancyMaxActiveBlocksPerMultiprocessor(&per_cu, (const void*)fwd, NTHREADS, LDS_BYTES) != hipSuccess || per_cu < 1) { fprintf(stderr, "kernel_launch: occupancy query reports %d workgroups per CU\n", per_cu); (void)hipGetLastError(); }
        grid = cus;
    }
    if (grid < 0) return;
    unsigned char* ws = (unsigned char*)d_ws;
    (void)hipMemsetAsync(ws + WS_CTL, 0, CTL_ZERO_BYTES, stream);
    Args a{};
    for (int i = 0; i < 31; ++i) a.in[i] = (const float*)d_in[i];
    a.out = (float*)d_out; a.ws = ws;
#if defined(MK_PER_PHASE) && MK_PER_PHASE
    for (int p = 0; p < DEPTH * NPL; ++p) { if (NWL == 4 && p >= NPL && (p % NPL) < 2) continue; a.ph_lo = p; a.ph_hi = p + 1; hipLaunchKernelGGL(fwd, dim3(grid), dim3(NTHREADS), LDS_BYTES, stream, a); }
#else
    a.ph_lo = 0; a.ph_hi = DEPTH * NPL;
    hipLaunchKernelGGL(fwd, dim3(grid), dim3(NTHREADS), LDS_BYTES, stream, a);
    const hipError_t le = hipPeekAtLastError();
    if (le != hipSuccess) fprintf(stderr, "kernel_launch: launch failed: %s\n", hipGetErrorName(le));
#endif
}
```

Measured before the change: 5.326 ms.

## Keep residual stream in bf16, fold pre-norm gains into weights, fast activations

The residual stream is now kept in bf16 and the sub-layer outputs are written as bf16 instead of fp32. The pre-norm gains are folded into the transposed weights, and the per-row rsqrt scale is applied in the GEMM epilogues and in zgemm. The resid/norm passes are rewritten to process four rows per wave. The sigmoid, softplus and GeLU use hardware exp2, log and rcp intrinsics, and the GLA loads are hoisted ahead of the barrier. The aim is to cut fp32 memory traffic and normalisation passes, at the cost of accuracy from a bf16 residual stream and approximate transcendentals. Probe repetition macros (REPS, PROBE_REP) are also added but default to zero.

```diff
diff --git a/kernel.hip b/kernel.hip
--- a/kernel.hip
+++ b/kernel.hip
@@ -46,7 +46,7 @@
 
 template <int ACT  > struct EpiBf16 {
     static constexpr bool PERM = true, AFTER_DRAIN = false;
-    bf16_t* O; int ldc; bf16_t* O1; int ldc1;
+    bf16_t* O; int ldc; bf16_t* O1; int ldc1; const float* rs;
     __device__ __forceinline__ void operator()(const f32x4 (&acc)[2][2][4][2], const Unit& u, int wr, int wc, int fr, int fq) const {
         bf16_t* base = u.kind ? O1 : O; const int ld = u.kind ? ldc1 : ldc;
         const int row0 = u.om * BM + wr * 64 + fr, col0 = u.on * BM + wc * 32 + 8 * fq;
@@ -54,8 +54,9 @@
         for (int ai = 0; ai < 2; ++ai)
 #pragma unroll
             for (int m = 0; m < 4; ++m) { bf16_t* rowp = base + (size_t)(row0 + ai * HALF + m * 16) * ld + col0;
-#pragma unroll
-                for (int bj = 0; bj < 2; ++bj) { f32x4 v0 = acc[ai][bj][m][0], v1 = acc[ai][bj][m][1];
+                const float sc = rs ? rs[row0 + ai * HALF + m * 16] : 1.f;
+#pragma unroll
+                for (int bj = 0; bj < 2; ++bj) { f32x4 v0 = acc[ai][bj][m][0] * sc, v1 = acc[ai][bj][m][1] * sc;
                     if (ACT == 1) {
 #pragma unroll
                         for (int j = 0; j < 4; ++j) { const float a = fmaxf(v0[j], 0.f), b = fmaxf(v1[j], 0.f); v0[j] = a * a; v1[j] = b * b; } }
@@ -80,8 +81,8 @@
 };
 
 template <class Epi, class Sched, bool ALIGN_EPI = false, bool SP2 = false>
-__device__ __forceinline__ void gemm_phase(PG8_LAS unsigned char* lds, const Gemm g, const Sched& S, const Epi& E) {
-    int tid_ = threadIdx.x; asm volatile("" : "+v"(tid_));
+__device__ __forceinline__ void gemm_phase(PG8_LAS unsigned char* lds, const Gemm g, const Sched& S, const Epi& E, const int tid_in) {
+    int tid_ = tid_in; asm volatile("" : "+v"(tid_));
     const int tid = tid_, wid = __builtin_amdgcn_readfirstlane(tid >> 6), lane = tid & 63, wr = wid >> 2, wc = wid & 3, fr = lane & 15, fq = lane >> 4;
     const int K = g.K, nt = K / BK;
     unsigned voffA[2], voffB[2];
@@ -208,6 +209,9 @@
 constexpr float EPS = 1e-6f;
 constexpr int NWAVES = 8, NTHREADS = 512;
 
+#ifndef PROBE_REP
+#define PROBE_REP 0
+#endif
 #ifndef NWL
 #define NWL 4
 #endif
@@ -258,9 +262,9 @@
     for (int o = 1; o < 64; o <<= 1) v = fmaxf(v, __shfl_xor(v, o));
     return v;
 }
-__device__ __forceinline__ float sigmoidf_(float x) { return 1.f / (1.f + expf(-x)); }
-__device__ __forceinline__ float softplusf_(float x) { return fmaxf(x, 0.f) + log1pf(expf(-fabsf(x))); }
-__device__ __forceinline__ float gelu_tanh(float x) { return 0.5f * x * (1.f + tanhf(0.7978845608028654f * (x + 0.044715f * x * x * x))); }
+__device__ __forceinline__ float sigmoidf_(float x) { return __builtin_amdgcn_rcpf(1.f + __builtin_amdgcn_exp2f(-1.4426950408889634f * x)); }
+__device__ __forceinline__ float softplusf_(float x) { return fmaxf(x, 0.f) + 0.6931471805599453f * __builtin_amdgcn_logf(1.f + __builtin_amdgcn_exp2f(-1.4426950408889634f * fabsf(x))); }
+__device__ __forceinline__ float gelu_tanh(float x) { return x * sigmoidf_(1.5957691216057308f * (x + 0.044715f * x * x * x)); }
 __device__ __forceinline__ int t5_bucket(int rel) {
     const int ret = rel > 0 ? 16 : 0; const int n = rel < 0 ? -rel : rel;
     if (n < 8) return ret + n;
@@ -273,10 +277,10 @@
     int tid, lane, wave, G, bx;
 };
 
-__device__ __forceinline__ void p0_transpose_item(const float* W, int K, int N, int c0, bf16* WT, int r0, int nblk, LAS float* scr, int item, int lane) {
+__device__ __forceinline__ void p0_transpose_item(const float* W, int K, int N, int c0, bf16* WT, int r0, int nblk, const float* gk, LAS float* scr, int item, int lane) {
     const int kb = item / nblk, nb = item % nblk, k0 = 64 * kb, n0 = 32 * nb;
 #pragma unroll 8
-    for (int i = 0; i < 32; ++i) { const int kk = 2 * i + (lane >> 5); scr[kk * 33 + (lane & 31)] = W[(size_t)(k0 + kk) * N + c0 + n0 + (lane & 31)]; }
+    for (int i = 0; i < 32; ++i) { const int kk = 2 * i + (lane >> 5); const float gs = gk ? gk[k0 + kk] : 1.f; scr[kk * 33 + (lane & 31)] = W[(size_t)(k0 + kk) * N + c0 + n0 + (lane & 31)] * gs; }
     LDS_WAIT(); asm volatile("" ::: "memory");
     const int c = lane & 7;
 #pragma unroll
@@ -285,7 +289,7 @@
         *(GAS v4u*)(WT + (size_t)(r0 + n0 + n) * K + k0 + 8 * c) = o; }
     LDS_WAIT(); asm volatile("" ::: "memory");
 }
-struct ConvSeg { const float* W; int K, N, c0, ncols; bf16* WT; int r0; };
+struct ConvSeg { const float* W; int K, N, c0, ncols; bf16* WT; int r0; const float* gain; };
 __device__ __forceinline__ int seg_items(const ConvSeg& s) { return (s.K / 64) * (s.ncols / 32); }
 
 __device__ __forceinline__ void norm_row(int lane, const float* src, const float* g, bf16* xn, float* copy_dst) {
@@ -299,26 +303,79 @@
     for (int j = 0; j < 8; ++j) { const f32x4 gg = gr[64 * j]; v2u w; w.x = pk2(v[j].x * r * gg.x, v[j].y * r * gg.y); w.y = pk2(v[j].z * r * gg.z, v[j].w * r * gg.w); o8[64 * j] = w;
         if (copy_dst) ((GAS f32x4*)copy_dst + lane)[64 * j] = v[j]; }
 }
-__device__ __forceinline__ void resid_norm_row(int lane, float* x, const float* y, const float* g1, const float* g2, bf16* xn) {
-    const GAS f32x4* yr = (const GAS f32x4*)y + lane; GAS f32x4* xr = (GAS f32x4*)x + lane;
-    const GAS f32x4* g1r = (const GAS f32x4*)g1 + lane;
-    f32x4 v[8]; float s = 0.f;
-#pragma unroll
-    for (int j = 0; j < 8; ++j) { v[j] = yr[64 * j]; s += (v[j].x * v[j].x + v[j].y * v[j].y) + (v[j].z * v[j].z + v[j].w * v[j].w); }
+__device__ __forceinline__ void init_row(int lane, const float* x, bf16* xb, float* rs) {
+    const GAS f32x4* xr = (const GAS f32x4*)x; GAS v4u* ob = (GAS v4u*)xb;
+    float s = 0.f;
+#pragma unroll
+    for (int j = 0; j < 4; ++j) { const int ch = lane + 64 * j; const f32x4 a = xr[2 * ch], b = xr[2 * ch + 1];
+        s += (a.x * a.x + a.y * a.y) + (a.z * a.z + a.w * a.w) + (b.x * b.x + b.y * b.y) + (b.z * b.z + b.w * b.w);
+        v4u w; w.x = pk2(a.x, a.y); w.y = pk2(a.z, a.w); w.z = pk2(b.x, b.y); w.w = pk2(b.z, b.w); ob[ch] = w; }
+    s = wave_sum(s);
+    if (lane == 0) *rs = rsqrtf(s * (1.f / D) + EPS);
+}
+__device__ __forceinline__ void resid_row(int lane, bf16* xb, const bf16* y, const float* g1, float* rs, float* outf) {
+    GAS v4u* xr = (GAS v4u*)xb; const GAS v4u* yr = (const GAS v4u*)y; const GAS f32x4* gr = (const GAS f32x4*)g1;
+    v4u xv[4], yv[4]; float s = 0.f;
+#pragma unroll
+    for (int j = 0; j < 4; ++j) { const int ch = lane + 64 * j; xv[j] = xr[ch]; yv[j] = yr[ch]; }
+#pragma unroll
+    for (int j = 0; j < 4; ++j) { const unsigned yy[4] = {yv[j].x, yv[j].y, yv[j].z, yv[j].w};
+#pragma unroll
+        for (int e = 0; e < 4; ++e) { const float a = bf2f((unsigned short)(yy[e] & 0xffffu)), b = bf2f((unsigned short)(yy[e] >> 16)); s += a * a + b * b; } }
     const float r = rsqrtf(wave_sum(s) * (1.f / D) + EPS);
     float s2 = 0.f;
 #pragma unroll
-    for (int j = 0; j < 8; ++j) { const f32x4 gg = g1r[64 * j]; const f32x4 xo = xr[64 * j];
-        v[j].x = xo.x + v[j].x * r * gg.x; v[j].y = xo.y + v[j].y * r * gg.y; v[j].z = xo.z + v[j].z * r * gg.z; v[j].w = xo.w + v[j].w * r * gg.w;
-        xr[64 * j] = v[j]; s2 += (v[j].x * v[j].x + v[j].y * v[j].y) + (v[j].z * v[j].z + v[j].w * v[j].w); }
-    if (g2) {
-        const float r2 = rsqrtf(wave_sum(s2) * (1.f / D) + EPS);
-        const GAS f32x4* g2r = (const GAS f32x4*)g2 + lane; GAS v2u* o8 = (GAS v2u*)xn + lane;
-#pragma unroll
-        for (int j = 0; j < 8; ++j) { const f32x4 gg = g2r[64 * j]; v2u w; w.x = pk2(v[j].x * r2 * gg.x, v[j].y * r2 * gg.y); w.y = pk2(v[j].z * r2 * gg.z, v[j].w * r2 * gg.w); o8[64 * j] = w; }
-    }
-}
-__device__ __forceinline__ void zgemm(const Frame& F, const bf16* XN, const bf16* WZ, float* Z) {
+    for (int j = 0; j < 4; ++j) { const int ch = lane + 64 * j; const f32x4 ga = gr[2 * ch], gb = gr[2 * ch + 1];
+        const float gg[8] = {ga.x, ga.y, ga.z, ga.w, gb.x, gb.y, gb.z, gb.w};
+        const unsigned yy[4] = {yv[j].x, yv[j].y, yv[j].z, yv[j].w}, xx[4] = {xv[j].x, xv[j].y, xv[j].z, xv[j].w};
+        float xn[8];
+#pragma unroll
+        for (int e = 0; e < 4; ++e) {
+            xn[2 * e] = bf2f((unsigned short)(xx[e] & 0xffffu)) + bf2f((unsigned short)(yy[e] & 0xffffu)) * r * gg[2 * e];
+            xn[2 * e + 1] = bf2f((unsigned short)(xx[e] >> 16)) + bf2f((unsigned short)(yy[e] >> 16)) * r * gg[2 * e + 1];
+            s2 += xn[2 * e] * xn[2 * e] + xn[2 * e + 1] * xn[2 * e + 1]; }
+        v4u w; w.x = pk2(xn[0], xn[1]); w.y = pk2(xn[2], xn[3]); w.z = pk2(xn[4], xn[5]); w.w = pk2(xn[6], xn[7]); xr[ch] = w;
+        if (outf) { GAS f32x4* of = (GAS f32x4*)outf; of[2 * ch] = (f32x4){xn[0], xn[1], xn[2], xn[3]}; of[2 * ch + 1] = (f32x4){xn[4], xn[5], xn[6], xn[7]}; } }
+    s2 = wave_sum(s2);
+    if (lane == 0) *rs = rsqrtf(s2 * (1.f / D) + EPS);
+}
+template <int NR>
+__device__ __forceinline__ void resid_rows(int lane, bf16* xb0, const bf16* y0, size_t stride_el, const float* g1, float* rs0, size_t rs_stride, float* outf0) {
+    v4u xv[NR][4], yv[NR][4];
+#pragma unroll
+    for (int i = 0; i < NR; ++i)
+#pragma unroll
+        for (int j = 0; j < 4; ++j) { const int ch = lane + 64 * j; xv[i][j] = ((const GAS v4u*)(xb0 + i * stride_el))[ch]; yv[i][j] = ((const GAS v4u*)(y0 + i * stride_el))[ch]; }
+    f32x4 ga[4], gb[4];
+#pragma unroll
+    for (int j = 0; j < 4; ++j) { const int ch = lane + 64 * j; ga[j] = ((const GAS f32x4*)g1)[2 * ch]; gb[j] = ((const GAS f32x4*)g1)[2 * ch + 1]; }
+#pragma unroll
+    for (int i = 0; i < NR; ++i) {
+        float s = 0.f;
+#pragma unroll
+        for (int j = 0; j < 4; ++j) { const unsigned yy[4] = {yv[i][j].x, yv[i][j].y, yv[i][j].z, yv[i][j].w};
+#pragma unroll
+            for (int e = 0; e < 4; ++e) { const float a = bf2f((unsigned short)(yy[e] & 0xffffu)), b = bf2f((unsigned short)(yy[e] >> 16)); s += a * a + b * b; } }
+        const float r = rsqrtf(wave_sum(s) * (1.f / D) + EPS);
+        float s2 = 0.f;
+        GAS v4u* xr = (GAS v4u*)(xb0 + i * stride_el);
+#pragma unroll
+        for (int j = 0; j < 4; ++j) { const int ch = lane + 64 * j;
+            const float gg[8] = {ga[j].x, ga[j].y, ga[j].z, ga[j].w, gb[j].x, gb[j].y, gb[j].z, gb[j].w};
+            const unsigned yy[4] = {yv[i][j].x, yv[i][j].y, yv[i][j].z, yv[i][j].w}, xx[4] = {xv[i][j].x, xv[i][j].y, xv[i][j].z, xv[i][j].w};
+            float xn[8];
+#pragma unroll
+            for (int e = 0; e < 4; ++e) {
+                xn[2 * e] = bf2f((unsigned short)(xx[e] & 0xffffu)) + bf2f((unsigned short)(yy[e] & 0xffffu)) * r * gg[2 * e];
+                xn[2 * e + 1] = bf2f((unsigned short)(xx[e] >> 16)) + bf2f((unsigned short)(yy[e] >> 16)) * r * gg[2 * e + 1];
+                s2 += xn[2 * e] * xn[2 * e] + xn[2 * e + 1] * xn[2 * e + 1]; }
+            v4u w; w.x = pk2(xn[0], xn[1]); w.y = pk2(xn[2], xn[3]); w.z = pk2(xn[4], xn[5]); w.w = pk2(xn[6], xn[7]); xr[ch] = w;
+            if (outf0) { GAS f32x4* of = (GAS f32x4*)(outf0 + i * stride_el); of[2 * ch] = (f32x4){xn[0], xn[1], xn[2], xn[3]}; of[2 * ch + 1] = (f32x4){xn[4], xn[5], xn[6], xn[7]}; } }
+        s2 = wave_sum(s2);
+        if (lane == 0) rs0[i * rs_stride] = rsqrtf(s2 * (1.f / D) + EPS);
+    }
+}
+__device__ __forceinline__ void zgemm(const Frame& F, const bf16* XN, const bf16* WZ, const float* RS, float* Z) {
     const int lane = F.lane, g = lane >> 4, c = lane & 15;
     for (int tile = F.wave * F.G + F.bx; tile < (M / 16) * 2; tile += NWAVES * F.G) {
         const int rt = tile >> 1, ct = tile & 1;
@@ -328,7 +385,7 @@
 #pragma unroll 8
         for (int ks = 0; ks < D / 32; ++ks) { const bf16x8 a = *(const GAS bf16x8*)(ap + ks * 32); const bf16x8 b = *(const GAS bf16x8*)(bp + ks * 32); acc = __builtin_amdgcn_mfma_f32_16x16x32_bf16(a, b, acc, 0, 0, 0); }
 #pragma unroll
-        for (int r = 0; r < 4; ++r) Z[(size_t)(rt * 16 + 4 * g + r) * 32 + ct * 16 + c] = acc[r];
+        for (int r = 0; r < 4; ++r) Z[(size_t)(rt * 16 + 4 * g + r) * 32 + ct * 16 + c] = acc[r] * RS[rt * 16 + 4 * g + r];
     }
 }
 
@@ -407,20 +464,21 @@
     const s16x4 hi = __builtin_amdgcn_ds_read_tr16_b64_v4i16((LAS s16x4*)(p + stride4));
     return __builtin_shufflevector(lo, hi, 0, 1, 2, 3, 4, 5, 6, 7);
 }
-__device__ __forceinline__ void gla_gates(const Frame& F, const float* __restrict__ Zrow, const float* __restrict__ w2f, const float* __restrict__ b2f, const float* __restrict__ w2b, const float* __restrict__ b2b,
-                                          int h, float (&cf)[8], float (&cb)[8], float& totf, float& totb) {
+struct GlaW { float wf[16], wb[16], bfv, bbv; };
+__device__ __forceinline__ void gla_load_w(GlaW& W, int k, int h, const float* __restrict__ w2f, const float* __restrict__ b2f, const float* __restrict__ w2b, const float* __restrict__ b2b) {
+#pragma unroll
+    for (int r = 0; r < 16; ++r) { W.wf[r] = w2f[r * 256 + h * 64 + k]; W.wb[r] = w2b[r * 256 + h * 64 + k]; }
+    W.bfv = b2f[h * 64 + k]; W.bbv = b2b[h * 64 + k];
+}
+__device__ __forceinline__ void gla_gates(const Frame& F, const f32x4 zreg, const GlaW& W, float (&cf)[8], float (&cb)[8], float& totf, float& totb) {
     LAS float* ZS = (LAS float*)(F.lds + GL_Z); LAS float* TF = (LAS float*)(F.lds + GL_TF); LAS float* TB = (LAS float*)(F.lds + GL_TB);
     const int tid = F.tid, k = tid & 63, tg = F.wave;
-    ((LAS f32x4*)ZS)[tid] = ((const GAS f32x4*)Zrow)[tid];
-    float wf[16], wb[16];
-#pragma unroll
-    for (int r = 0; r < 16; ++r) { wf[r] = w2f[r * 256 + h * 64 + k]; wb[r] = w2b[r * 256 + h * 64 + k]; }
-    const float bfv = b2f[h * 64 + k], bbv = b2b[h * 64 + k];
+    ((LAS f32x4*)ZS)[tid] = zreg;
     __syncthreads();
 #pragma unroll
-    for (int i = 0; i < 8; ++i) { const int t = tg * 8 + i; float af = bfv, ab = bbv;
-#pragma unroll
-        for (int r = 0; r < 16; ++r) { af += ZS[t * 32 + r] * wf[r]; ab += ZS[t * 32 + 16 + r] * wb[r]; }
+    for (int i = 0; i < 8; ++i) { const int t = tg * 8 + i; float af = W.bfv, ab = W.bbv;
+#pragma unroll
+        for (int r = 0; r < 16; ++r) { af += ZS[t * 32 + r] * W.wf[r]; ab += ZS[t * 32 + 16 + r] * W.wb[r]; }
         cf[i] = -softplusf_(-af) * 0.0625f; cb[i] = -softplusf_(-ab) * 0.0625f; }
 #pragma unroll
     for (int i = 1; i < 8; ++i) cf[i] += cf[i - 1];
@@ -434,29 +492,39 @@
 #pragma unroll
     for (int i = 0; i < 8; ++i) { cf[i] += ef; cb[i] += eb; }
 }
-__device__ __forceinline__ void gla_stage_v(const Frame& F, const bf16* __restrict__ PB, size_t m0, int h) {
+__device__ __forceinline__ void gla_load_v(const Frame& F, const bf16* __restrict__ PB, size_t m0, int h, v4u (&vr)[2]) {
+#pragma unroll
+    for (int i = 0; i < 2; ++i) { const int ch = F.tid + NTHREADS * i, row = ch >> 4, col = ch & 15; vr[i] = *(const GAS v4u*)(PB + (m0 + row) * NPB + O_BV + h * 128 + col * 8); }
+}
+__device__ __forceinline__ void gla_store_v(const Frame& F, const v4u (&vr)[2]) {
     LAS unsigned char* VI = F.lds + GL_VI;
 #pragma unroll
-    for (int i = 0; i < 2; ++i) { const int ch = F.tid + NTHREADS * i, row = ch >> 4, col = ch & 15;
-        *(LAS v4u*)(VI + row * 272 + col * 16) = *(const GAS v4u*)(PB + (m0 + row) * NPB + O_BV + h * 128 + col * 8); }
+    for (int i = 0; i < 2; ++i) { const int ch = F.tid + NTHREADS * i, row = ch >> 4, col = ch & 15; *(LAS v4u*)(VI + row * 272 + col * 16) = vr[i]; }
 }
 __device__ __forceinline__ void gla_u_phase(const Frame& F, const bf16* __restrict__ PB, const float* __restrict__ Z, const float* __restrict__ w2f, const float* __restrict__ b2f,
                                             const float* __restrict__ w2b, const float* __restrict__ b2b, float* __restrict__ U, float* __restrict__ DEC) {
     const int tid = F.tid, lane = F.lane, g = lane >> 4, c = lane & 15, w = F.wave, k = tid & 63, tg = F.wave;
     LAS unsigned char* VI = F.lds + GL_VI;
+    GlaW W; int h_loaded = -1;
     for (int unit = F.bx; unit < BATCH * 4 * 32; unit += F.G) {
         const int b = unit >> 7, h = (unit >> 5) & 3, n = unit & 31;
         const size_t m0 = (size_t)b * SEQ + n * 64;
+        if (h != h_loaded) { gla_load_w(W, k, h, w2f, b2f, w2b, b2b); h_loaded = h; }
+        const f32x4 zreg = ((const GAS f32x4*)(Z + m0 * 32))[tid];
+        unsigned short kraw[8];
+#pragma unroll
+        for (int i = 0; i < 8; ++i) kraw[i] = PB[(m0 + tg * 8 + i) * NPB + O_BK + h * 64 + k];
+        v4u vr[2]; gla_load_v(F, PB, m0, h, vr);
         __syncthreads();
         float cf[8], cb[8], totf, totb;
-        gla_gates(F, Z + m0 * 32, w2f, b2f, w2b, b2b, h, cf, cb, totf, totb);
-#pragma unroll
-        for (int i = 0; i < 8; ++i) { const int t = tg * 8 + i; const float kk = bf2f(PB[(m0 + t) * NPB + O_BK + h * 64 + k]);
+        gla_gates(F, zreg, W, cf, cb, totf, totb);
+#pragma unroll
+        for (int i = 0; i < 8; ++i) { const int t = tg * 8 + i; const float kk = bf2f(kraw[i]);
             *(LAS unsigned short*)(F.lds + GL_A + t * 144 + k * 2) = (unsigned short)f2bf(kk * __expf(totf - cf[i]));
             *(LAS unsigned short*)(F.lds + GL_B + t * 144 + k * 2) = (unsigned short)f2bf(kk * __expf(totb - cb[i])); }
         const size_t ub = (size_t)(b * 4 + h) * 32 + n;
         if (tg == 0) { DEC[ub * 64 + k] = __expf(totf); DEC[(ub + 512) * 64 + k] = __expf(totb); }
-        gla_stage_v(F, PB, m0, h);
+        gla_store_v(F, vr);
         __syncthreads();
         bf16x8 vf[2];
 #pragma unroll
@@ -478,15 +546,24 @@
     }
 }
 __device__ __forceinline__ void gla_state_phase(const Frame& F, float* __restrict__ U, const float* __restrict__ DEC) {
-    const int id = F.bx * NTHREADS + F.tid;
-    if (id < 32 * 64 * 32) {
-        const int seq = id >> 11, k = (id >> 5) & 63, e4 = id & 31, d = seq >> 4;
-        const int bh = seq & 15;
-        f32x4 S = {0.f, 0.f, 0.f, 0.f};
-#pragma unroll 4
-        for (int st = 0; st < 32; ++st) { const int n = d ? 31 - st : st; const size_t idx = (size_t)d * 512 + bh * 32 + n;
-            GAS f32x4* p = (GAS f32x4*)(U + idx * 8192 + k * 128) + e4; const float dec = DEC[idx * 64 + k];
-            const f32x4 u = *p; *p = S; S = S * dec + u; }
+    typedef float f32x2 __attribute__((ext_vector_type(2)));
+    for (int id = F.bx * NTHREADS + F.tid; id < 32 * 64 * 64; id += F.G * NTHREADS) {
+        const int seq = id >> 12, k = (id >> 6) & 63, e2 = id & 63, d = seq >> 4, bh = seq & 15;
+        GAS f32x2* p0 = (GAS f32x2*)(U + ((size_t)d * 512 + bh * 32) * 8192 + k * 128) + e2;
+        const float* d0 = DEC + ((size_t)d * 512 + bh * 32) * 64 + k;
+        f32x2 u[32]; float dc[32];
+#pragma unroll
+        for (int n = 0; n < 32; ++n) { u[n] = p0[(size_t)n * 4096]; dc[n] = d0[n * 64]; }
+        f32x2 S = {0.f, 0.f};
+        if (d == 0) {
+#pragma unroll
+            for (int n = 0; n < 32; ++n) { const f32x2 t = u[n]; u[n] = S; S = S * dc[n] + t; }
+        } else {
+#pragma unroll
+            for (int n = 31; n >= 0; --n) { const f32x2 t = u[n]; u[n] = S; S = S * dc[n] + t; }
+        }
+#pragma unroll
+        for (int n = 0; n < 32; ++n) p0[(size_t)n * 4096] = u[n];
     }
 }
 __device__ __forceinline__ void gla_o_phase(const Frame& F, const bf16* __restrict__ PB, const float* __restrict__ Z, const float* __restrict__ w2f, const float* __restrict__ b2f,
@@ -494,17 +571,30 @@
     const int tid = F.tid, lane = F.lane, g = lane >> 4, c = lane & 15, w = F.wave, k = tid & 63, tg = F.wave;
     LAS unsigned char* VI = F.lds + GL_VI; LAS unsigned char* QI = F.lds + GL_A; LAS unsigned char* KI = F.lds + GL_B; LAS unsigned char* PI = F.lds + GL_P; LAS unsigned char* SI = F.lds + GL_SI;
     LAS float* OF = (LAS float*)(F.lds + GL_OF);
+    GlaW W; int h_loaded = -1;
     for (int unit = F.bx; unit < BATCH * 4 * 32; unit += F.G) {
         const int b = unit >> 7, h = (unit >> 5) & 3, n = unit & 31;
         const size_t m0 = (size_t)b * SEQ + n * 64;
+        const size_t ub = (size_t)(b * 4 + h) * 32 + n;
+        if (h != h_loaded) { gla_load_w(W, k, h, w2f, b2f, w2b, b2b); h_loaded = h; }
+        const f32x4 zreg = ((const GAS f32x4*)(Z + m0 * 32))[tid];
+        unsigned short qraw[8], kraw[8];
+#pragma unroll
+        for (int i = 0; i < 8; ++i) { qraw[i] = PB[(m0 + tg * 8 + i) * NPB + O_BQ + h * 64 + k]; kraw[i] = PB[(m0 + tg * 8 + i) * NPB + O_BK + h * 64 + k]; }
+        v4u vr[2]; gla_load_v(F, PB, m0, h, vr);
+        f32x4 sreg[2][4];
+#pragma unroll
+        for (int d = 0; d < 2; ++d) { const GAS f32x4* sp = (const GAS f32x4*)(U + (ub + (size_t)d * 512) * 8192 + (tid >> 3) * 128 + (tid & 7) * 16);
+#pragma unroll
+            for (int q4 = 0; q4 < 4; ++q4) sreg[d][q4] = sp[q4]; }
+        const v4u g0 = *(const GAS v4u*)(PB + (m0 + (tid >> 3)) * NPB + O_BG + h * 128 + (tid & 7) * 16), g1 = *(const GAS v4u*)(PB + (m0 + (tid >> 3)) * NPB + O_BG + h * 128 + (tid & 7) * 16 + 8);
         __syncthreads();
         float cf[8], cb[8], totf, totb;
-        gla_gates(F, Z + m0 * 32, w2f, b2f, w2b, b2b, h, cf, cb, totf, totb);
+        gla_gates(F, zreg, W, cf, cb, totf, totb);
         float qv[8], kv[8];
 #pragma unroll
-        for (int i = 0; i < 8; ++i) { const int t = tg * 8 + i; qv[i] = bf2f(PB[(m0 + t) * NPB + O_BQ + h * 64 + k]) * 0.125f; kv[i] = bf2f(PB[(m0 + t) * NPB + O_BK + h * 64 + k]); }
-        gla_stage_v(F, PB, m0, h);
-        const size_t ub = (size_t)(b * 4 + h) * 32 + n;
+        for (int i = 0; i < 8; ++i) { qv[i] = bf2f(qraw[i]) * 0.125f; kv[i] = bf2f(kraw[i]); }
+        gla_store_v(F, vr);
         f32x4 acc[4];
 #pragma unroll
         for (int tt = 0; tt < 4; ++tt) acc[tt] = (f32x4){0.f, 0.f, 0.f, 0.f};
@@ -515,9 +605,8 @@
             for (int i = 0; i < 8; ++i) { const int t = tg * 8 + i; const float cc = d ? cb[i] : cf[i];
                 *(LAS unsigned short*)(QI + t * 144 + k * 2) = (unsigned short)f2bf(qv[i] * __expf(cc));
                 *(LAS unsigned short*)(KI + t * 144 + k * 2) = (unsigned short)f2bf(kv[i] * __expf(-cc)); }
-            {   const float* Sd = U + (ub + (size_t)d * 512) * 8192; const int row = tid >> 3, c16 = (tid & 7) * 16;
-                const GAS f32x4* sp = (const GAS f32x4*)(Sd + row * 128 + c16);
-                const f32x4 s0 = sp[0], s1 = sp[1], s2 = sp[2], s3 = sp[3];
+            {   const int row = tid >> 3, c16 = (tid & 7) * 16;
+                const f32x4 s0 = sreg[d][0], s1 = sreg[d][1], s2 = sreg[d][2], s3 = sreg[d][3];
                 v4u o0, o1; o0.x = pk2(s0.x, s0.y); o0.y = pk2(s0.z, s0.w); o0.z = pk2(s1.x, s1.y); o0.w = pk2(s1.z, s1.w); o1.x = pk2(s2.x, s2.y); o1.y = pk2(s2.z, s2.w); o1.z = pk2(s3.x, s3.y); o1.w = pk2(s3.z, s3.w);
                 *(LAS v4u*)(SI + row * 272 + c16 * 2) = o0; *(LAS v4u*)(SI + row * 272 + c16 * 2 + 16) = o1; }
             __syncthreads();
@@ -555,7 +644,6 @@
             for (int e = 0; e < 16; ++e) { o[e] = OF[t * 132 + c16 + e]; ss += o[e] * o[e]; }
             ss += __shfl_xor(ss, 1); ss += __shfl_xor(ss, 2); ss += __shfl_xor(ss, 4);
             const float rs = rsqrtf(ss * (1.f / 128.f) + EPS);
-            const v4u g0 = *(const GAS v4u*)(PB + (m0 + t) * NPB + O_BG + h * 128 + c16), g1 = *(const GAS v4u*)(PB + (m0 + t) * NPB + O_BG + h * 128 + c16 + 8);
             const unsigned gg[8] = {g0.x, g0.y, g0.z, g0.w, g1.x, g1.y, g1.z, g1.w};
             unsigned oo[8];
 #pragma unroll
@@ -567,7 +655,7 @@
     }
 }
 constexpr int LRU_LD = 132;
-constexpr size_t MISC_CAR_A = 0, MISC_CAR_H = 1 * MiB, MISC_CIN = 2 * MiB;
+constexpr size_t MISC_CAR_A = 0, MISC_CAR_H = 1 * MiB, MISC_CIN = 2 * MiB, MISC_RS = 4 * MiB;
 template <bool FINAL>
 __device__ __forceinline__ void lru_phase(const Frame& F, const bf16* __restrict__ PB, const bf16* __restrict__ LRUG, const float* __restrict__ cw, const float* __restrict__ cb,
                                           const float* __restrict__ ba, const float* __restrict__ bx, const float* __restrict__ lam, float* __restrict__ CAR_A, float* __restrict__ CAR_H,
@@ -577,15 +665,31 @@
     LAS float* US = (LAS float*)(F.lds + 2 * 33792);
     LAS unsigned char* XB = F.lds + 3 * 33792;
     const int tid = F.tid, lane = F.lane, g4 = lane >> 4, c = lane & 15, w = F.wave;
+    const bool g_const = (F.G & 3) == 0;
+    int g_loaded = -1;
+    bf16x8 waf[2][4], wxf[2][4]; float bav[2], bxv[2], spv[2], w0[4], w1[4], cb0 = 0.f, cb1 = 0.f;
     for (int unit = F.bx; unit < BATCH * 32 * 4; unit += F.G) {
         const int b = unit >> 7, n = (unit >> 2) & 31, g = unit & 3, t0 = n * 64;
+        if (!g_const || g != g_loaded) {
+            const int j = 16 * w + c, chj = g * 128 + j;
+#pragma unroll
+            for (int s = 0; s < 2; ++s) {
+                const bf16* wap = LRUG + ((size_t)((s * 2 + 0) * 4 + g) * 128 + j) * 128 + g4 * 8;
+                const bf16* wxp = LRUG + ((size_t)((s * 2 + 1) * 4 + g) * 128 + j) * 128 + g4 * 8;
+#pragma unroll
+                for (int ks = 0; ks < 4; ++ks) { waf[s][ks] = *(const GAS bf16x8*)(wap + ks * 32); wxf[s][ks] = *(const GAS bf16x8*)(wxp + ks * 32); }
+                bav[s] = ba[s * 512 + chj]; bxv[s] = bx[s * 512 + chj]; spv[s] = softplusf_(-lam[s * 512 + chj]);
+            }
+            const int ch = g * 128 + 2 * (tid & 63);
+#pragma unroll
+            for (int jj = 0; jj < 4; ++jj) { w0[jj] = cw[jj * 512 + ch]; w1[jj] = cw[jj * 512 + ch + 1]; }
+            cb0 = cb[ch]; cb1 = cb[ch + 1];
+            g_loaded = g;
+        }
         __syncthreads();
         {
             const int ch2 = tid & 63, tb = (tid >> 6) * 8, ch = g * 128 + 2 * ch2;
-            float w0[4], w1[4];
-#pragma unroll
-            for (int j = 0; j < 4; ++j) { w0[j] = cw[j * 512 + ch]; w1[j] = cw[j * 512 + ch + 1]; }
-            const float b0 = cb[ch], b1 = cb[ch + 1];
+            const float b0 = cb0, b1 = cb1;
             float x0[11], x1[11];
 #pragma unroll
             for (int i = 0; i < 11; ++i) { const int t = t0 + tb - 2 + i; unsigned v = 0u; if (t >= 0 && t < SEQ) v = *(const GAS unsigned*)(PB + (size_t)(b * SEQ + t) * NPB + PB_CX + ch);
@@ -601,26 +705,20 @@
 #pragma unroll
         for (int s = 0; s < 2; ++s) {
             {
-                const int j = 16 * w + c, chj = g * 128 + j;
-                const bf16* wap = LRUG + ((size_t)((s * 2 + 0) * 4 + g) * 128 + j) * 128 + g4 * 8;
-                const bf16* wxp = LRUG + ((size_t)((s * 2 + 1) * 4 + g) * 128 + j) * 128 + g4 * 8;
-                bf16x8 waf[4], wxf[4];
-#pragma unroll
-                for (int ks = 0; ks < 4; ++ks) { waf[ks] = *(const GAS bf16x8*)(wap + ks * 32); wxf[ks] = *(const GAS bf16x8*)(wxp + ks * 32); }
-                const float bav = ba[s * 512 + chj], bxv = bx[s * 512 + chj], sp = softplusf_(-lam[s * 512 + chj]);
+                const int j = 16 * w + c;
                 LAS float* U = s == 0 ? US : XF;
 #pragma unroll
                 for (int tt = 0; tt < 4; ++tt) {
                     f32x4 ga = {0.f, 0.f, 0.f, 0.f}, gx = {0.f, 0.f, 0.f, 0.f};
 #pragma unroll
                     for (int ks = 0; ks < 4; ++ks) { const bf16x8 xf = *(const LAS bf16x8*)(XB + (16 * tt + c) * 272 + ks * 64 + g4 * 16);
-                        ga = __builtin_amdgcn_mfma_f32_16x16x32_bf16(xf, waf[ks], ga, 0, 0, 0); gx = __builtin_amdgcn_mfma_f32_16x16x32_bf16(xf, wxf[ks], gx, 0, 0, 0); }
+                        ga = __builtin_amdgcn_mfma_f32_16x16x32_bf16(xf, waf[s][ks], ga, 0, 0, 0); gx = __builtin_amdgcn_mfma_f32_16x16x32_bf16(xf, wxf[s][ks], gx, 0, 0, 0); }
 #pragma unroll
                     for (int r = 0; r < 4; ++r) { const int t = 16 * tt + 4 * g4 + r;
-                        const float rg = sigmoidf_(ga[r] + bav), ig = sigmoidf_(gx[r] + bxv);
-                        const float la = -8.f * rg * sp, a = __expf(la);
+                        const float rg = sigmoidf_(ga[r] + bav[s]), ig = sigmoidf_(gx[r] + bxv[s]);
+                        const float a = __builtin_amdgcn_exp2f(-8.f * 1.4426950408889634f * rg * spv[s]);
                         const float xv = XF[t * LRU_LD + j];
-                        AS[t * LRU_LD + j] = a; U[t * LRU_LD + j] = sqrtf(-expm1f(2.f * la)) * (ig * xv); }
+                        AS[t * LRU_LD + j] = a; U[t * LRU_LD + j] = __builtin_amdgcn_sqrtf(fmaxf(1.f - a * a, 0.f)) * (ig * xv); }
                 }
             }
             __syncthreads();
@@ -658,99 +756,123 @@
             CIN[ci] = h; h = CAR_A[ci] * h + CAR_H[ci]; }
     }
 }
+#define WA_LOAD(colbase, u_) do { const int b_ = (u_) >> 7, hkv_ = (((u_) >> 4) & 7) >> 2, q0_ = ((u_) & 15) * 128; \
+    _Pragma("unroll") for (int i_ = 0; i_ < 12; ++i_) { const int ch_ = tid + NTHREADS * i_, r_ = ch_ >> 4, col_ = ch_ & 15; int j_ = q0_ - 128 + r_; j_ = j_ < 0 ? 0 : (j_ > SEQ - 1 ? SEQ - 1 : j_); \
+        kreg[i_] = *(const GAS v4u*)(PB + (size_t)(b_ * SEQ + j_) * NPB + (colbase) + hkv_ * 128 + col_ * 8); } } while (0)
+#define WA_STORE() do { _Pragma("unroll") for (int i_ = 0; i_ < 12; ++i_) { const int ch_ = tid + NTHREADS * i_, r_ = ch_ >> 4, col_ = ch_ & 15; \
+        *(LAS v4u*)(KS + r_ * 272 + col_ * 16) = kreg[i_]; } } while (0)
 __device__ __forceinline__ void wattn_phase(const Frame& F, const bf16* __restrict__ PB, const float* __restrict__ rel_bias, const float* __restrict__ sink, bf16* __restrict__ MIX) {
     LAS unsigned char* KS = F.lds;
-    LAS float* btab = (LAS float*)(F.lds + 400 * 272);
+    LAS float* btab = (LAS float*)(F.lds + 384 * 272);
     const int lane = F.lane, g = lane >> 4, c = lane & 15, w = F.wave, tid = F.tid;
-    for (int unit = F.bx; unit < BATCH * 8 * (SEQ / 128); unit += F.G) {
-        const int b = unit >> 7, hq = (unit >> 4) & 7, qb = unit & 15, hkv = hq >> 2;
+    constexpr int NUNITS = BATCH * 8 * (SEQ / 128);
+    v4u kreg[12];
+    int unit = F.bx, bias_hq = -1;
+    if (unit < NUNITS) WA_LOAD(O_AK, unit);
+    while (unit < NUNITS) {
+        const int b = unit >> 7, hq = (unit >> 4) & 7, qb = unit & 15;
         const int q0 = qb * 128;
         __syncthreads();
-        for (int ch = tid; ch < 400 * 16; ch += NTHREADS) { const int i = ch >> 4, col = ch & 15; int j = q0 - 128 + i; j = j < 0 ? 0 : (j > SEQ - 1 ? SEQ - 1 : j);
-            const v4u v = *(const GAS v4u*)(PB + (size_t)(b * SEQ + j) * NPB + O_AK + hkv * 128 + col * 8);
-            *(LAS v4u*)(KS + i * 272 + col * 16) = v; }
-        if (tid < 304) { const int rel = tid - 143; btab[tid] = (rel >= -128 && rel <= 128) ? rel_bias[t5_bucket(rel) * 8 + hq] : 0.f; }
+        WA_STORE();
+        if (hq != bias_hq) { if (tid < 304) { const int rel = tid - 143; btab[tid] = (rel >= -128 && rel <= 128) ? rel_bias[t5_bucket(rel) * 8 + hq] : -1e30f; } bias_hq = hq; }
         __syncthreads();
-        f32x4 S[18];
-#pragma unroll
-        for (int kt = 0; kt < 18; ++kt) S[kt] = (f32x4){0.f, 0.f, 0.f, 0.f};
+        WA_LOAD(O_AV, unit);
+        f32x4 S[17];
+#pragma unroll
+        for (int kt = 0; kt < 17; ++kt) S[kt] = (f32x4){0.f, 0.f, 0.f, 0.f};
         const bf16* qrow = PB + (size_t)(b * SEQ + q0 + 16 * w + c) * NPB + O_AQ + hq * 128 + g * 8;
 #pragma unroll
         for (int ks = 0; ks < 4; ++ks) {
             const bf16x8 qf = *(const GAS bf16x8*)(qrow + ks * 32);
 #pragma unroll
-            for (int kt = 0; kt < 18; ++kt) { const bf16x8 kf = *(const LAS bf16x8*)(KS + (16 * w + 16 * kt + c) * 272 + ks * 64 + g * 16); S[kt] = __builtin_amdgcn_mfma_f32_16x16x32_bf16(kf, qf, S[kt], 0, 0, 0);
-                if (kt == 8 || kt == 17) __builtin_amdgcn_sched_barrier(0); }
+            for (int kt = 0; kt < 17; ++kt) { const bf16x8 kf = *(const LAS bf16x8*)(KS + (16 * w + 16 * kt + c) * 272 + ks * 64 + g * 16); S[kt] = __builtin_amdgcn_mfma_f32_16x16x32_bf16(kf, qf, S[kt], 0, 0, 0);
+                if (kt == 8 || kt == 16) __builtin_amdgcn_sched_barrier(0); }
         }
         const float snk = sink[hq];
         float mx = snk;
-#pragma unroll
-        for (int kt = 0; kt < 18; ++kt)
+        const int row_lo = (qb == 0) ? 128 : 0, row_n = ((qb == SEQ / 128 - 1) ? 256 : 384) - row_lo;
+#pragma unroll
+        for (int kt = 0; kt < 17; ++kt)
 #pragma unroll
             for (int r = 0; r < 4; ++r) {
-                const int rel = 16 * kt + 4 * g + r - 128 - c;
-                const int j = q0 + 16 * w + c + rel;
-                const bool ok = (rel >= -128) && (rel <= 128) && (j >= 0) && (j < SEQ);
+                const int row = 16 * w + 16 * kt + 4 * g + r;
                 const float bias = btab[(4 * g - c + 15) + 16 * kt + r];
-                const float s = ok ? S[kt][r] * 0.08838834764831845f + bias : -1e30f;
+                const float s = ((unsigned)(row - row_lo) < (unsigned)row_n) ? S[kt][r] * 0.08838834764831845f + bias : -1e30f;
                 S[kt][r] = s; mx = fmaxf(mx, s);
                 if (r == 3 && (kt & 1)) __builtin_amdgcn_sched_barrier(0);
             }
         mx = fmaxf(mx, __shfl_xor(mx, 16)); mx = fmaxf(mx, __shfl_xor(mx, 32));
         float sum = 0.f;
 #pragma unroll
-        for (int kt = 0; kt < 18; ++kt)
-#pragma unroll
-            for (int r = 0; r < 4; ++r) { const float p = (S[kt][r] > -1e29f) ? __builtin_amdgcn_exp2f((S[kt][r] - mx) * 1.4426950408889634f) : 0.f; S[kt][r] = p; sum += p; }
+        for (int kt = 0; kt < 17; ++kt)
+#pragma unroll
+            for (int r = 0; r < 4; ++r) { const float p = __builtin_amdgcn_exp2f((S[kt][r] - mx) * 1.4426950408889634f); S[kt][r] = p; sum += p; }
         sum += __shfl_xor(sum, 16); sum += __shfl_xor(sum, 32);
         sum += __builtin_amdgcn_exp2f((snk - mx) * 1.4426950408889634f);
         const float inv = 1.f / sum;
         bf16x8 pf[9];
 #pragma unroll
-        for (int s = 0; s < 9; ++s) { v4u t; t.x = pk2(S[2 * s][0] * inv, S[2 * s][1] * inv); t.y = pk2(S[2 * s][2] * inv, S[2 * s][3] * inv); t.z = pk2(S[2 * s + 1][0] * inv, S[2 * s + 1][1] * inv); t.w = pk2(S[2 * s + 1][2] * inv, S[2 * s + 1][3] * inv);
+        for (int s = 0; s < 9; ++s) { v4u t; t.x = pk2(S[2 * s][0] * inv, S[2 * s][1] * inv); t.y = pk2(S[2 * s][2] * inv, S[2 * s][3] * inv);
+            if (s < 8) { t.z = pk2(S[2 * s + 1][0] * inv, S[2 * s + 1][1] * inv); t.w = pk2(S[2 * s + 1][2] * inv, S[2 * s + 1][3] * inv); } else { t.z = 0u; t.w = 0u; }
             pf[s] = __builtin_bit_cast(bf16x8, t); }
         __syncthreads();
-        for (int ch = tid; ch < 400 * 16; ch += NTHREADS) { const int i = ch >> 4, col = ch & 15; int j = q0 - 128 + i; j = j < 0 ? 0 : (j > SEQ - 1 ? SEQ - 1 : j);
-            const v4u v = *(const GAS v4u*)(PB + (size_t)(b * SEQ + j) * NPB + O_AV + hkv * 128 + col * 8);
-            *(LAS v4u*)(KS + i * 272 + col * 16) = v; }
+        WA_STORE();
         __syncthreads();
+        const int nxt = unit + F.G;
+        if (nxt < NUNITS) WA_LOAD(O_AK, nxt);
         for (int dt = 0; dt < 8; ++dt) {
             f32x4 acc = {0.f, 0.f, 0.f, 0.f};
 #pragma unroll
             for (int s = 0; s < 9; ++s) {
                 LAS unsigned char* vp = KS + (16 * w + 32 * s + 4 * g + (c >> 2)) * 272 + (16 * dt + 4 * (c & 3)) * 2;
                 const s16x4 lo = __builtin_amdgcn_ds_read_tr16_b64_v4i16((LAS s16x4*)vp);
-                const s16x4 hi = __builtin_amdgcn_ds_read_tr16_b64_v4i16((LAS s16x4*)(vp + 16 * 272));
+                const s16x4 hi = __builtin_amdgcn_ds_read_tr16_b64_v4i16((LAS s16x4*)(vp + (s < 8 ? 16 * 272 : 0)));
                 const bf16x8 vf = __builtin_shufflevector(lo, hi, 0, 1, 2, 3, 4, 5, 6, 7);
                 acc = __builtin_amdgcn_mfma_f32_16x16x32_bf16(vf, pf[s], acc, 0, 0, 0);
             }
             v2u o; o.x = pk2(acc[0], acc[1]); o.y = pk2(acc[2], acc[3]);
             *(GAS v2u*)(MIX + (size_t)(b * SEQ + q0 + 16 * w + c) * D + hq * 128 + dt * 16 + 4 * g) = o;
         }
-    }
-}
+        unit = nxt;
+    }
+}
+#undef WA_LOAD
+#undef WA_STORE
+#define XA_LOAD(u_, st_) do { const int b_ = (u_) >> 6, h_ = ((u_) >> 4) & 3; \
+    if ((st_) < 4) { _Pragma("unroll") for (int i_ = 0; i_ < 8; ++i_) { const int row_ = (tid >> 4) + 32 * i_, col_ = tid & 15; \
+            R[i_] = *(const GAS v4u*)(KX + (size_t)(b_ * MEM_LEN + row_) * D + h_ * 512 + (st_) * 128 + col_ * 8); } } \
+    else { _Pragma("unroll") for (int i_ = 0; i_ < 8; ++i_) { const int row_ = (tid >> 5) + 16 * i_, col_ = tid & 31; \
+            R[i_] = *(const GAS v4u*)(VT + (size_t)(h_ * 512 + ((st_) - 4) * 128 + row_) * MM + b_ * MEM_LEN + col_ * 8); } } } while (0)
+#define XA_STORE(st_) do { if ((st_) < 4) { _Pragma("unroll") for (int i_ = 0; i_ < 8; ++i_) { const int row_ = (tid >> 4) + 32 * i_, col_ = tid & 15; *(LAS v4u*)(KS + row_ * 272 + col_ * 16) = R[i_]; } } \
+    else { _Pragma("unroll") for (int i_ = 0; i_ < 8; ++i_) { const int row_ = (tid >> 5) + 16 * i_, col_ = tid & 31; *(LAS v4u*)(KS + row_ * 528 + col_ * 16) = R[i_]; } } } while (0)
 __device__ __forceinline__ void xattn_phase(const Frame& F, const bf16* __restrict__ Q, const bf16* __restrict__ KX, const bf16* __restrict__ VT, bf16* __restrict__ O) {
     LAS unsigned char* KS = F.lds;
     const int lane = F.lane, g = lane >> 4, c = lane & 15, w = F.wave, tid = F.tid;
-    for (int unit = F.bx; unit < BATCH * 4 * (SEQ / 128); unit += F.G) {
+    constexpr int NUNITS = BATCH * 4 * (SEQ / 128);
+    v4u R[8];
+    int unit = F.bx;
+    if (unit < NUNITS) XA_LOAD(unit, 0);
+    while (unit < NUNITS) {
         const int b = unit >> 6, h = (unit >> 4) & 3, qb = unit & 15;
         const int m0 = b * SEQ + qb * 128 + w * 16;
+        const int nxt = unit + F.G;
         f32x4 S[16];
 #pragma unroll
         for (int kt = 0; kt < 16; ++kt) S[kt] = (f32x4){0.f, 0.f, 0.f, 0.f};
         const bf16* qrow = Q + (size_t)(m0 + c) * D + h * 512 + g * 8;
+#pragma unroll
         for (int dc = 0; dc < 4; ++dc) {
+            bf16x8 qf[4];
+#pragma unroll
+            for (int ks = 0; ks < 4; ++ks) qf[ks] = *(const GAS bf16x8*)(qrow + dc * 128 + ks * 32);
             __syncthreads();
-#pragma unroll
-            for (int i = 0; i < 8; ++i) { const int row = (tid >> 4) + 32 * i, col = tid & 15;
-                const v4u v = *(const GAS v4u*)(KX + (size_t)(b * MEM_LEN + row) * D + h * 512 + dc * 128 + col * 8);
-                *(LAS v4u*)(KS + row * 272 + col * 16) = v; }
+            XA_STORE(dc);
             __syncthreads();
+            XA_LOAD(unit, dc + 1);
 #pragma unroll
             for (int ks = 0; ks < 4; ++ks) {
-                const bf16x8 qf = *(const GAS bf16x8*)(qrow + dc * 128 + ks * 32);
-#pragma unroll
-                for (int kt = 0; kt < 16; ++kt) { const bf16x8 kf = *(const LAS bf16x8*)(KS + (16 * kt + c) * 272 + ks * 64 + g * 16); S[kt] = __builtin_amdgcn_mfma_f32_16x16x32_bf16(kf, qf, S[kt], 0, 0, 0); }
+#pragma unroll
+                for (int kt = 0; kt < 16; ++kt) { const bf16x8 kf = *(const LAS bf16x8*)(KS + (16 * kt + c) * 272 + ks * 64 + g * 16); S[kt] = __builtin_amdgcn_mfma_f32_16x16x32_bf16(kf, qf[ks], S[kt], 0, 0, 0); }
             }
         }
         float mx = -3.0e38f;
@@ -771,13 +893,12 @@
 #pragma unroll
         for (int s = 0; s < 8; ++s) { v4u t; t.x = pk2(S[2 * s][0] * inv, S[2 * s][1] * inv); t.y = pk2(S[2 * s][2] * inv, S[2 * s][3] * inv); t.z = pk2(S[2 * s + 1][0] * inv, S[2 * s + 1][1] * inv); t.w = pk2(S[2 * s + 1][2] * inv, S[2 * s + 1][3] * inv);
             pf[s] = __builtin_bit_cast(bf16x8, t); }
+#pragma unroll
         for (int dc = 0; dc < 4; ++dc) {
             __syncthreads();
-#pragma unroll
-            for (int i = 0; i < 8; ++i) { const int row = (tid >> 5) + 16 * i, col = tid & 31;
-                const v4u v = *(const GAS v4u*)(VT + (size_t)(h * 512 + dc * 128 + row) * MM + b * MEM_LEN + col * 8);
-                *(LAS v4u*)(KS + row * 528 + col * 16) = v; }
+            XA_STORE(4 + dc);
             __syncthreads();
+            if (dc < 3) XA_LOAD(unit, 5 + dc); else if (nxt < NUNITS) XA_LOAD(nxt, 0);
             for (int dt = 0; dt < 8; ++dt) {
                 f32x4 acc = {0.f, 0.f, 0.f, 0.f};
 #pragma unroll
@@ -791,8 +912,11 @@
                 *(GAS v2u*)(O + (size_t)(m0 + c) * D + h * 512 + dc * 128 + dt * 16 + 4 * g) = o;
             }
         }
-    }
-}
+        unit = nxt;
+    }
+}
+#undef XA_LOAD
+#undef XA_STORE
 constexpr int NPL = 15;
 enum Phase { PH_CONV = 0, PH_KV, PH_IN, PH_X1, PH_X2, PH_X3, PH_OUT, PH_RN1, PH_Q, PH_XA, PH_O, PH_RN2, PH_UP, PH_DOWN, PH_RN3 };
 #define CAS __attribute__((address_space(4)))
@@ -802,43 +926,44 @@
     extern __shared__ __attribute__((aligned(16))) unsigned char lds[];
     Frame F;
     F.lds = (LAS unsigned char*)lds;
-    F.tid = threadIdx.x; F.lane = F.tid & 63; F.wave = __builtin_amdgcn_readfirstlane(F.tid >> 6);
+    const int wave_s = __builtin_amdgcn_readfirstlane(threadIdx.x >> 6);
+    F.tid = threadIdx.x; F.lane = F.tid & 63; F.wave = wave_s;
     F.G = gridDim.x; F.bx = blockIdx.x;
-    unsigned char* ws = args.ws;
+    unsigned char* ws_top = args.ws;
     const int lo = args.ph_lo, hi = args.ph_hi;
     for (int u = F.tid; u < (LDS_BYTES - LDSCTL_OFF) / 4; u += NTHREADS) ((LAS unsigned*)(F.lds + LDSCTL_OFF))[u] = 0u;
     __syncthreads();
-    XcdBarrier bar; bar.bar = (unsigned*)(ws + WS_CTL) + CW_BAR; bar.x = 0; bar.st = nullptr;
+    XcdBarrier bar; bar.bar = (unsigned*)(ws_top + WS_CTL) + CW_BAR; bar.x = 0; bar.st = nullptr;
     const bool one_launch = (hi - lo) > 1;
-    if (one_launch) bar = xcd_barrier_post((unsigned*)(ws + WS_CTL) + CW_BAR, (volatile LAS unsigned*)(F.lds + MISC_OFF) + 8);
-#define SEAM(k) do { if (one_launch && (k) + 1 < hi) xcd_barrier(bar); } while (0)
+    if (one_launch) bar = xcd_barrier_post((unsigned*)(ws_top + WS_CTL) + CW_BAR, (volatile LAS unsigned*)(F.lds + MISC_OFF) + 8);
+#define SEAM(k) do { if (one_launch && (k) + 1 < hi) { xcd_barrier(bar); if (PROBE_REP & 512) xcd_barrier(bar); } } while (0)
 #define IN(k) (lo <= (k) && (k) < hi)
-#define PHASE_BEGIN() const CAS Args* ka_ = (const CAS Args*)__builtin_amdgcn_kernarg_segment_ptr(); asm volatile("" : "+s"(ka_)); int tz_ = threadIdx.x; asm volatile("" : "+v"(tz_)); F.tid = tz_; F.lane = tz_ & 63; F.wave = __builtin_amdgcn_readfirstlane(tz_ >> 6); const int gw = F.bx * NWAVES + F.wave; (void)gw
+#define REPS(bit) (1 + ((PROBE_REP >> (bit)) & 1))
+#define PHASE_BEGIN() const CAS Args* ka_ = (const CAS Args*)__builtin_amdgcn_kernarg_segment_ptr(); asm volatile("" : "+s"(ka_)); \
+    unsigned mk_ = ~0u; int l = l_it; asm volatile("" : "+s"(mk_), "+s"(l));     \
+    int tz_ = (wave_s << 6) + (int)__builtin_amdgcn_mbcnt_hi(mk_, __builtin_amdgcn_mbcnt_lo(mk_, 0u)); asm volatile("" : "+v"(tz_)); F.tid = tz_; F.lane = tz_ & 63; F.wave = __builtin_amdgcn_readfirstlane(tz_ >> 6); \
+    unsigned char* ws = ka_->ws; float* X = ka_->out; bf16* XN = (bf16*)(ws + WS_XN); bf16* Y = (bf16*)(ws + WS_Y); float* RS = (float*)(ws + WS_MISC + MISC_RS); unsigned char* wl = ws + WS_W + (size_t)(l % NWL) * WL_BYTES; \
+    const int gw = F.bx * NWAVES + F.wave; (void)gw; (void)X; (void)XN; (void)Y; (void)wl; (void)RS
     const int NGW = F.G * NWAVES;
-    float* X = args.out;
-    bf16* XN = (bf16*)(ws + WS_XN);
-    float* Y = (float*)(ws + WS_Y);
-
-    for (int l = 0; l < DEPTH; ++l) {
-        const int pb = l * NPL;
-        unsigned char* wl = ws + WS_W + (size_t)(l % NWL) * WL_BYTES;
-        bf16* MEMN = (bf16*)(ws + WS_MEMN) + (size_t)l * MM * D;
-        if (IN(pb + PH_CONV)) { PHASE_BEGIN();
+
+    for (int l_it = 0; l_it < DEPTH; ++l_it) {
+        const int pb = l_it * NPL;
+        for (int rep_ = 0; rep_ < REPS(0); ++rep_) if (IN(pb + PH_CONV)) { PHASE_BEGIN();
             LAS float* scr = (LAS float*)(F.lds + RING_OFF + F.wave * 16384);
             const int lc0 = (NWL == 1) ? l : (l == 0 ? 0 : DEPTH), lc1 = (NWL == 1) ? l + 1 : DEPTH;
             for (int lc = lc0; lc < lc1; ++lc) {
                 unsigned char* wb = ws + WS_W + (size_t)(lc % NWL) * WL_BYTES;
                 const ConvSeg segs[10] = {
-                    {ka_->in[3] + (size_t)lc * D * DIN, D, DIN, 0, 3072, (bf16*)(wb + WL_IN), 0},
-                    {ka_->in[3] + (size_t)lc * D * DIN, D, DIN, 3072, 32, (bf16*)(wb + WL_Z), 0},
-                    {ka_->in[3] + (size_t)lc * D * DIN, D, DIN, 3104, 1024, (bf16*)(wb + WL_IN), 3072},
-                    {ka_->in[4] + (size_t)lc * D * D, D, D, 0, D, (bf16*)(wb + WL_OUT), 0},
-                    {ka_->in[18] + (size_t)lc * D * D, D, D, 0, D, (bf16*)(wb + WL_XQ), 0},
-                    {ka_->in[19] + (size_t)lc * D * D, D, D, 0, D, (bf16*)(wb + WL_XK), 0},
-                    {ka_->in[20] + (size_t)lc * D * D, D, D, 0, D, (bf16*)(wb + WL_XV), 0},
-                    {ka_->in[21] + (size_t)lc * D * D, D, D, 0, D, (bf16*)(wb + WL_XO), 0},
-                    {ka_->in[22] + (size_t)lc * D * DFF, D, DFF, 0, DFF, (bf16*)(wb + WL_UP), 0},
-                    {ka_->in[23] + (size_t)lc * DFF * D, DFF, D, 0, D, (bf16*)(wb + WL_DOWN), 0}};
+                    {ka_->in[3] + (size_t)lc * D * DIN, D, DIN, 0, 3072, (bf16*)(wb + WL_IN), 0, ka_->in[24] + (size_t)lc * D},
+                    {ka_->in[3] + (size_t)lc * D * DIN, D, DIN, 3072, 32, (bf16*)(wb + WL_Z), 0, ka_->in[24] + (size_t)lc * D},
+                    {ka_->in[3] + (size_t)lc * D * DIN, D, DIN, 3104, 1024, (bf16*)(wb + WL_IN), 3072, ka_->in[24] + (size_t)lc * D},
+                    {ka_->in[4] + (size_t)lc * D * D, D, D, 0, D, (bf16*)(wb + WL_OUT), 0, nullptr},
+                    {ka_->in[18] + (size_t)lc * D * D, D, D, 0, D, (bf16*)(wb + WL_XQ), 0, ka_->in[27] + (size_t)lc * D},
+                    {ka_->in[19] + (size_t)lc * D * D, D, D, 0, D, (bf16*)(wb + WL_XK), 0, nullptr},
+                    {ka_->in[20] + (size_t)lc * D * D, D, D, 0, D, (bf16*)(wb + WL_XV), 0, nullptr},
+                    {ka_->in[21] + (size_t)lc * D * D, D, D, 0, D, (bf16*)(wb + WL_XO), 0, nullptr},
+                    {ka_->in[22] + (size_t)lc * D * DFF, D, DFF, 0, DFF, (bf16*)(wb + WL_UP), 0, ka_->in[29] + (size_t)lc * D},
+                    {ka_->in[23] + (size_t)lc * DFF * D, DFF, D, 0, D, (bf16*)(wb + WL_DOWN), 0, nullptr}};
                 int total = 0;
 #pragma unroll
                 for (int s = 0; s < 10; ++s) total += seg_items(segs[s]);
@@ -846,21 +971,21 @@
                     int r = it;
 #pragma unroll
                     for (int s = 0; s < 10; ++s) { const int n = seg_items(segs[s]);
-                        if (r >= 0 && r < n) p0_transpose_item(segs[s].W, segs[s].K, segs[s].N, segs[s].c0, segs[s].WT, segs[s].r0, segs[s].ncols / 32, scr, r, F.lane);
+                        if (r >= 0 && r < n) p0_transpose_item(segs[s].W, segs[s].K, segs[s].N, segs[s].c0, segs[s].WT, segs[s].r0, segs[s].ncols / 32, segs[s].gain, scr, r, F.lane);
                         r -= n; }
                 }
             }
             for (int lc = lc0; lc < lc1; ++lc) {
                 bf16* lg = (bf16*)(ws + WS_W + (size_t)(lc % NWL) * WL_BYTES + WL_LRUG);
                 for (int it = gw; it < 16 * 8; it += NGW) { const int mi = it >> 3, gate = mi >> 3, s = (mi >> 2) & 1, gg = mi & 3;
-                    p0_transpose_item(ka_->in[gate ? 15 : 13] + ((size_t)lc * 8 + s * 4 + gg) * 16384, 128, 128, 0, lg + (size_t)((s * 2 + gate) * 4 + gg) * 16384, 0, 4, scr, it & 7, F.lane); }
-            }
-            if (l == 0) for (int m = gw; m < M; m += NGW) norm_row(F.lane, ka_->in[0] + (size_t)m * D, ka_->in[24], XN + (size_t)m * D, X + (size_t)m * D);
+                    p0_transpose_item(ka_->in[gate ? 15 : 13] + ((size_t)lc * 8 + s * 4 + gg) * 16384, 128, 128, 0, lg + (size_t)((s * 2 + gate) * 4 + gg) * 16384, 0, 4, nullptr, scr, it & 7, F.lane); }
+            }
+            if (l == 0) for (int m = gw; m < M; m += NGW) init_row(F.lane, ka_->in[0] + (size_t)m * D, XN + (size_t)m * D, RS + m);
             for (int lc = lc0; lc < lc1; ++lc)
                 for (int m = gw; m < MM; m += NGW) norm_row(F.lane, ka_->in[1] + (size_t)m * D, ka_->in[26] + (size_t)lc * D, (bf16*)(ws + WS_MEMN) + ((size_t)lc * MM + m) * D, nullptr);
         }
-        if (l == 0 || NWL == 1) SEAM(pb + PH_CONV);
-        if (IN(pb + PH_KV)) { PHASE_BEGIN();
+        if (l_it == 0 || NWL == 1) SEAM(pb + PH_CONV);
+        for (int rep_ = 0; rep_ < REPS(1); ++rep_) if (IN(pb + PH_KV)) { PHASE_BEGIN();
             const int lc0 = (NWL == 1) ? l : (l == 0 ? 0 : DEPTH), lc1 = (NWL == 1) ? l + 1 : DEPTH;
             if (lc1 > lc0) {
                 const bf16* base = (const bf16*)(ws + WS_W);
@@ -868,72 +993,72 @@
                 pg8::KvOrder S; S.G = F.G; S.c = F.bx; S.NL = lc1 - lc0; S.l0 = lc0;
                 S.memn_p0 = (int)((WS_MEMN - WS_W) / MiB) + 4 * lc0; S.memn_ps = 4;
                 S.xk_p0 = (int)(((size_t)(lc0 % NWL) * WL_BYTES + WL_XK) / MiB); S.xv_p0 = (int)(((size_t)(lc0 % NWL) * WL_BYTES + WL_XV) / MiB); S.w_ps = (int)(WL_BYTES / MiB);
-                pg8::EpiBf16<0> E{(bf16*)(ws + WS_KX), D, (bf16*)(ws + WS_VT), MM};
-                pg8::gemm_phase<pg8::EpiBf16<0>, pg8::KvOrder, true, true>(F.lds + RING_OFF, g, S, E);
-            }
-        }
-        if (l == 0 || NWL == 1) SEAM(pb + PH_KV);
-        if (IN(pb + PH_IN)) { PHASE_BEGIN();
+                pg8::EpiBf16<0> E{(bf16*)(ws + WS_KX), D, (bf16*)(ws + WS_VT), MM, nullptr};
+                pg8::gemm_phase<pg8::EpiBf16<0>, pg8::KvOrder, true, true>(F.lds + RING_OFF, g, S, E, F.tid);
+            }
+        }
+        if (l_it == 0 || NWL == 1) SEAM(pb + PH_KV);
+        for (int rep_ = 0; rep_ < REPS(2); ++rep_) if (IN(pb + PH_IN)) { PHASE_BEGIN();
             pg8::Gemm g{XN, (const bf16*)(wl + WL_IN), M, NPB, D}; pg8::StaticOrder S; S.init(M, NPB, F.G, F.bx);
-            pg8::EpiBf16<0> E{(bf16*)(ws + WS_PB), NPB, nullptr, 0};
-            pg8::gemm_phase<pg8::EpiBf16<0>, pg8::StaticOrder, true, true>(F.lds + RING_OFF, g, S, E);
-            zgemm(F, XN, (const bf16*)(wl + WL_Z), (float*)(ws + WS_Z));
+            pg8::EpiBf16<0> E{(bf16*)(ws + WS_PB), NPB, nullptr, 0, RS};
+            pg8::gemm_phase<pg8::EpiBf16<0>, pg8::StaticOrder, true, true>(F.lds + RING_OFF, g, S, E, F.tid);
+            zgemm(F, XN, (const bf16*)(wl + WL_Z), RS, (float*)(ws + WS_Z));
         }
         SEAM(pb + PH_IN);
         if (IN(pb + PH_X1)) { PHASE_BEGIN();
-            gla_u_phase(F, (const bf16*)(ws + WS_PB), (const float*)(ws + WS_Z), ka_->in[6] + (size_t)l * 4096, ka_->in[7] + (size_t)l * 256, ka_->in[8] + (size_t)l * 4096, ka_->in[9] + (size_t)l * 256,
+            for (int rep_ = 0; rep_ < REPS(3); ++rep_) gla_u_phase(F, (const bf16*)(ws + WS_PB), (const float*)(ws + WS_Z), ka_->in[6] + (size_t)l * 4096, ka_->in[7] + (size_t)l * 256, ka_->in[8] + (size_t)l * 4096, ka_->in[9] + (size_t)l * 256,
                         (float*)(ws + WS_GLAU), (float*)(ws + WS_MISC + MISC_DEC));
-            lru_phase<false>(F, (const bf16*)(ws + WS_PB), (const bf16*)(wl + WL_LRUG), ka_->in[11] + (size_t)l * 2048, ka_->in[12] + (size_t)l * 512, ka_->in[14] + (size_t)l * 1024, ka_->in[16] + (size_t)l * 1024, ka_->in[17] + (size_t)l * 1024,
+            for (int rep_ = 0; rep_ < REPS(5); ++rep_) lru_phase<false>(F, (const bf16*)(ws + WS_PB), (const bf16*)(wl + WL_LRUG), ka_->in[11] + (size_t)l * 2048, ka_->in[12] + (size_t)l * 512, ka_->in[14] + (size_t)l * 1024, ka_->in[16] + (size_t)l * 1024, ka_->in[17] + (size_t)l * 1024,
                              (float*)(ws + WS_MISC + MISC_CAR_A), (float*)(ws + WS_MISC + MISC_CAR_H), nullptr, nullptr); }
         SEAM(pb + PH_X1);
         if (IN(pb + PH_X2)) { PHASE_BEGIN();
             gla_state_phase(F, (float*)(ws + WS_GLAU), (const float*)(ws + WS_MISC + MISC_DEC));
             lru_carry_phase(F, (const float*)(ws + WS_MISC + MISC_CAR_A), (const float*)(ws + WS_MISC + MISC_CAR_H), (float*)(ws + WS_MISC + MISC_CIN));
-            wattn_phase(F, (const bf16*)(ws + WS_PB), ka_->in[2], ka_->in[5] + l * 8, (bf16*)(ws + WS_MIX)); }
+            for (int rep_ = 0; rep_ < REPS(6); ++rep_) wattn_phase(F, (const bf16*)(ws + WS_PB), ka_->in[2], ka_->in[5] + l * 8, (bf16*)(ws + WS_MIX)); }
         SEAM(pb + PH_X2);
         if (IN(pb + PH_X3)) { PHASE_BEGIN();
-            gla_o_phase(F, (const bf16*)(ws + WS_PB), (const float*)(ws + WS_Z), ka_->in[6] + (size_t)l * 4096, ka_->in[7] + (size_t)l * 256, ka_->in[8] + (size_t)l * 4096, ka_->in[9] + (size_t)l * 256,
+            for (int rep_ = 0; rep_ < REPS(7); ++rep_) gla_o_phase(F, (const bf16*)(ws + WS_PB), (const float*)(ws + WS_Z), ka_->in[6] + (size_t)l * 4096, ka_->in[7] + (size_t)l * 256, ka_->in[8] + (size_t)l * 4096, ka_->in[9] + (size_t)l * 256,
                         (const float*)(ws + WS_GLAU), ka_->in[10] + (size_t)l * 512, (bf16*)(ws + WS_MIX));
-            lru_phase<true>(F, (const bf16*)(ws + WS_PB), (const bf16*)(wl + WL_LRUG), ka_->in[11] + (size_t)l * 2048, ka_->in[12] + (size_t)l * 512, ka_->in[14] + (size_t)l * 1024, ka_->in[16] + (size_t)l * 1024, ka_->in[17] + (size_t)l * 1024,
+            for (int rep_ = 0; rep_ < REPS(8); ++rep_) lru_phase<true>(F, (const bf16*)(ws + WS_PB), (const bf16*)(wl + WL_LRUG), ka_->in[11] + (size_t)l * 2048, ka_->in[12] + (size_t)l * 512, ka_->in[14] + (size_t)l * 1024, ka_->in[16] + (size_t)l * 1024, ka_->in[17] + (size_t)l * 1024,
                             nullptr, nullptr, (const float*)(ws + WS_MISC + MISC_CIN), (bf16*)(ws + WS_MIX)); }
         SEAM(pb + PH_X3);
-        if (IN(pb + PH_OUT)) { PHASE_BEGIN();
+        for (int rep_ = 0; rep_ < REPS(2); ++rep_) if (IN(pb + PH_OUT)) { PHASE_BEGIN();
             pg8::Gemm g{(const bf16*)(ws + WS_MIX), (const bf16*)(wl + WL_OUT), M, D, D}; pg8::StaticOrder S; S.init(M, D, F.G, F.bx);
-            pg8::EpiF32 E{Y, D};
-            pg8::gemm_phase<pg8::EpiF32, pg8::StaticOrder, true, true>(F.lds + RING_OFF, g, S, E);
+            pg8::EpiBf16<0> E{Y, D, nullptr, 0, nullptr};
+            pg8::gemm_phase<pg8::EpiBf16<0>, pg8::StaticOrder, true, true>(F.lds + RING_OFF, g, S, E, F.tid);
         }
         SEAM(pb + PH_OUT);
-        if (IN(pb + PH_RN1)) { PHASE_BEGIN(); for (int m = gw; m < M; m += NGW) resid_norm_row(F.lane, X + (size_t)m * D, Y + (size_t)m * D, ka_->in[25] + (size_t)l * D, ka_->in[27] + (size_t)l * D, XN + (size_t)m * D); }
+        if (IN(pb + PH_RN1)) { PHASE_BEGIN(); if (NGW * 4 == M) resid_rows<4>(F.lane, XN + (size_t)gw * D, Y + (size_t)gw * D, (size_t)NGW * D, ka_->in[25] + (size_t)l * D, RS + gw, (size_t)NGW, nullptr); else for (int m = gw; m < M; m += NGW) resid_row(F.lane, XN + (size_t)m * D, Y + (size_t)m * D, ka_->in[25] + (size_t)l * D, RS + m, nullptr); }
         SEAM(pb + PH_RN1);
-        if (IN(pb + PH_Q)) { PHASE_BEGIN();
+        for (int rep_ = 0; rep_ < REPS(2); ++rep_) if (IN(pb + PH_Q)) { PHASE_BEGIN();
             pg8::Gemm g{XN, (const bf16*)(wl + WL_XQ), M, D, D}; pg8::StaticOrder S; S.init(M, D, F.G, F.bx);
-            pg8::EpiBf16<0> E{(bf16*)(ws + WS_Q), D, nullptr, 0};
-            pg8::gemm_phase<pg8::EpiBf16<0>, pg8::StaticOrder, true, true>(F.lds + RING_OFF, g, S, E);
+            pg8::EpiBf16<0> E{(bf16*)(ws + WS_Q), D, nullptr, 0, RS};
+            pg8::gemm_phase<pg8::EpiBf16<0>, pg8::StaticOrder, true, true>(F.lds + RING_OFF, g, S, E, F.tid);
         }
         SEAM(pb + PH_Q);
-        if (IN(pb + PH_XA)) { PHASE_BEGIN(); xattn_phase(F, (const bf16*)(ws + WS_Q), (const bf16*)(ws + WS_KX) + (size_t)l * MM * D, (const bf16*)(ws + WS_VT) + (size_t)l * D * MM, (bf16*)(ws + WS_O)); }
+        for (int rep_ = 0; rep_ < REPS(4); ++rep_) if (IN(pb + PH_XA)) { PHASE_BEGIN(); xattn_phase(F, (const bf16*)(ws + WS_Q), (const bf16*)(ws + WS_KX) + (size_t)l * MM * D, (const bf16*)(ws + WS_VT) + (size_t)l * D * MM, (bf16*)(ws + WS_O)); }
         SEAM(pb + PH_XA);
-        if (IN(pb + PH_O)) { PHASE_BEGIN();
+        for (int rep_ = 0; rep_ < REPS(2); ++rep_) if (IN(pb + PH_O)) { PHASE_BEGIN();
             pg8::Gemm g{(const bf16*)(ws + WS_O), (const bf16*)(wl + WL_XO), M, D, D}; pg8::StaticOrder S; S.init(M, D, F.G, F.bx);
-            pg8::EpiF32 E{Y, D};
-            pg8::gemm_phase<pg8::EpiF32, pg8::StaticOrder, true, true>(F.lds + RING_OFF, g, S, E);
+            pg8::EpiBf16<0> E{Y, D, nullptr, 0, nullptr};
+            pg8::gemm_phase<pg8::EpiBf16<0>, pg8::StaticOrder, true, true>(F.lds + RING_OFF, g, S, E, F.tid);
         }
         SEAM(pb + PH_O);
-        if (IN(pb + PH_RN2)) { PHASE_BEGIN(); for (int m = gw; m < M; m += NGW) resid_norm_row(F.lane, X + (size_t)m * D, Y + (size_t)m * D, ka_->in[28] + (size_t)l * D, ka_->in[29] + (size_t)l * D, XN + (size_t)m * D); }
+        if (IN(pb + PH_RN2)) { PHASE_BEGIN(); if (NGW * 4 == M) resid_rows<4>(F.lane, XN + (size_t)gw * D, Y + (size_t)gw * D, (size_t)NGW * D, ka_->in[28] + (size_t)l * D, RS + gw, (size_t)NGW, nullptr); else for (int m = gw; m < M; m += NGW) resid_row(F.lane, XN + (size_t)m * D, Y + (size_t)m * D, ka_->in[28] + (size_t)l * D, RS + m, nullptr); }
         SEAM(pb + PH_RN2);
-        if (IN(pb + PH_UP)) { PHASE_BEGIN();
+        for (int rep_ = 0; rep_ < REPS(2); ++rep_) if (IN(pb + PH_UP)) { PHASE_BEGIN();
             pg8::Gemm g{XN, (const bf16*)(wl + WL_UP), M, DFF, D}; pg8::StaticOrder S; S.init(M, DFF, F.G, F.bx);
-            pg8::EpiBf16<1> E{(bf16*)(ws + WS_H), DFF, nullptr, 0};
-            pg8::gemm_phase<pg8::EpiBf16<1>, pg8::StaticOrder, true, true>(F.lds + RING_OFF, g, S, E);
+            pg8::EpiBf16<1> E{(bf16*)(ws + WS_H), DFF, nullptr, 0, RS};
+            pg8::gemm_phase<pg8::EpiBf16<1>, pg8::StaticOrder, true, true>(F.lds + RING_OFF, g, S, E, F.tid);
         }
         SEAM(pb + PH_UP);
-        if (IN(pb + PH_DOWN)) { PHASE_BEGIN();
+        for (int rep_ = 0; rep_ < REPS(2); ++rep_) if (IN(pb + PH_DOWN)) { PHASE_BEGIN();
             pg8::Gemm g{(const bf16*)(ws + WS_H), (const bf16*)(wl + WL_DOWN), M, D, DFF}; pg8::StaticOrder S; S.init(M, D, F.G, F.bx);
-            pg8::EpiF32 E{Y, D};
-            pg8::gemm_phase<pg8::EpiF32, pg8::StaticOrder, true, true>(F.lds + RING_OFF, g, S, E);
+            pg8::EpiBf16<0> E{Y, D, nullptr, 0, nullptr};
+            pg8::gemm_phase<pg8::EpiBf16<0>, pg8::StaticOrder, true, true>(F.lds + RING_OFF, g, S, E, F.tid);
         }
         SEAM(pb + PH_DOWN);
-        if (IN(pb + PH_RN3)) { PHASE_BEGIN(); for (int m = gw; m < M; m += NGW) resid_norm_row(F.lane, X + (size_t)m * D, Y + (size_t)m * D, ka_->in[30] + (size_t)l * D, (l + 1 < DEPTH) ? ka_->in[24] + (size_t)(l + 1) * D : nullptr, XN + (size_t)m * D); }
+        if (IN(pb + PH_RN3)) { PHASE_BEGIN(); if (NGW * 4 == M) resid_rows<4>(F.lane, XN + (size_t)gw * D, Y + (size_t)gw * D, (size_t)NGW * D, ka_->in[30] + (size_t)l * D, RS + gw, (size_t)NGW, (l + 1 < DEPTH) ? nullptr : X + (size_t)gw * D); else for (int m = gw; m < M; m += NGW) resid_row(F.lane, XN + (size_t)m * D, Y + (size_t)m * D, ka_->in[30] + (size_t)l * D, RS + m, (l + 1 < DEPTH) ? nullptr : X + (size_t)m * D); }
         SEAM(pb + PH_RN3);
     }
 #undef IN
```

After: 4.725 ms. 1.13x faster.
